# Kernel tuning notes

Measured on AMD Instinct MI355X. Metric: run time of the kernel, lower is better.

## Reference

```python
"""Hybrid autoregressive decoder trunk: 4 layers, YOCO-style dual path.

Layers 1..DEPTH//2 (path A) mix tokens with an S5 diagonal complex state-space layer.
The residual stream after the last A layer (after its second macaron FFN) is
compressed once into a multi-head-latent-attention latent, a decoupled rotary key and
the up-projected per-head keys/values. Every later layer (path B) attends causally to
that single shared K/V with its own query-side projections (DeepSeek-V3 style MLA).
Every layer: macaron half-step SwiGLU FFN -> [token mixer || 4-head memory
cross-attention] behind one combined input projection and one output projection ->
macaron half-step SwiGLU FFN, each sub-layer wrapped in sandwich RMSNorm.

Inputs:  x (BATCH, SEQ, D_MODEL) f32, mem (BATCH, 256, D_MODEL) f32,
         positions (BATCH, SEQ) int32, plus parameters.
Output:  (BATCH, SEQ, D_MODEL).
"""
import math
import jax, jax.numpy as jnp
from jax import lax

D_MODEL = 2048
BATCH = 4
SEQ = 4096
DEPTH = 4

N_A_LAYERS = DEPTH // 2
N_B_LAYERS = DEPTH - N_A_LAYERS
MIX_WIDTH = D_MODEL
N_MEM = 256
MEM_HEADS = 4
MEM_HEAD_DIM = 128
MEM_WIDTH = MEM_HEADS * MEM_HEAD_DIM
TOK_WIDTH = MIX_WIDTH - MEM_WIDTH
S5_GROUP = 16
S5_GROUPS = TOK_WIDTH // S5_GROUP
S5_STATE = 64
S5_DT_MIN = 1e-3
S5_DT_MAX = 1e-1
MLA_NOPE = 128
MLA_ROPE = 64
MLA_V = 128
MLA_HEADS = TOK_WIDTH // MLA_V
MLA_Q_RANK = 512
MLA_KV_RANK = 512
ROPE_THETA = 10000.0
D_FF = 5632
Q_BLOCK = 128
EPS = 1e-6


def rmsnorm(x, g):
    xf = x.astype(jnp.float32)
    y = xf * lax.rsqrt(jnp.mean(xf * xf, axis=-1, keepdims=True) + EPS)
    return (y * g.astype(jnp.float32)).astype(x.dtype)


def swiglu(h, w_gate, w_up, w_down):
    return (jax.nn.silu(h @ w_gate) * (h @ w_up)) @ w_down


def rope_tables(positions):
    inv_freq = ROPE_THETA ** (-jnp.arange(0, MLA_ROPE, 2, dtype=jnp.float32) / MLA_ROPE)
    ang = positions.astype(jnp.float32)[..., None] * inv_freq
    return jnp.cos(ang), jnp.sin(ang)


def apply_rope(t, cos, sin):
    half = t.shape[-1] // 2
    tf = t.astype(jnp.float32)
    t1, t2 = tf[..., :half], tf[..., half:]
    return jnp.concatenate([t1 * cos - t2 * sin, t1 * sin + t2 * cos], axis=-1).astype(t.dtype)


def s5_mix(u, lam_re, lam_im, b_re, b_im, c_re, c_im, d, log_dt, w_glu, b_glu):
    """S5 MIMO diagonal SSM per channel group, ZOH, associative scan, then GLU.
    u (B, S, TOK_WIDTH) -> (B, S, TOK_WIDTH)."""
    bsz, seq, _ = u.shape
    f32 = jnp.float32
    uf = u.astype(f32).reshape(bsz, seq, S5_GROUPS, S5_GROUP)
    lam = lax.complex(lam_re.astype(f32), lam_im.astype(f32))
    dt = jnp.exp(log_dt.astype(f32))[:, None]
    lam_bar = jnp.exp(lam * dt)
    b = lax.complex(b_re.astype(f32), b_im.astype(f32))
    b_bar = ((lam_bar - 1.0) / lam)[..., None] * b
    bu = jnp.einsum('gpc,bsgc->bsgp', b_bar, uf.astype(jnp.complex64))
    a = jnp.broadcast_to(lam_bar, bu.shape)

    def combine(left, right):
        a_l, b_l = left
        a_r, b_r = right
        return a_r * a_l, a_r * b_l + b_r

    _, states = lax.associative_scan(combine, (a, bu), axis=1)
    c = lax.complex(c_re.astype(f32), c_im.astype(f32))
    y = jnp.real(jnp.einsum('gcp,bsgp->bsgc', c, states)) + d.astype(f32).reshape(S5_GROUPS, S5_GROUP) * uf
    y = jax.nn.gelu(y.reshape(bsz, seq, TOK_WIDTH))
    y = y * jax.nn.sigmoid(y @ w_glu.astype(f32) + b_glu.astype(f32))
    return y.astype(u.dtype)


def shared_latent_kv(x, kv_in_norm, w_dkv, kv_norm, w_uk, w_uv, w_kr, cos, sin):
    """Compressed KV latent + decoupled rotary key, computed once for all B layers."""
    bsz, seq, _ = x.shape
    h = rmsnorm(x, kv_in_norm)
    c_kv = rmsnorm(h @ w_dkv, kv_norm)
    k_nope = (c_kv @ w_uk).reshape(bsz, seq, MLA_HEADS, MLA_NOPE)
    v = (c_kv @ w_uv).reshape(bsz, seq, MLA_HEADS, MLA_V)
    k_rope = apply_rope(h @ w_kr, cos, sin)
    return k_nope, k_rope, v


def mla_attend(q_nope, q_rope, k_nope, k_rope, v):
    """Causal MLA attention swept in 128-query blocks over the key prefix."""
    bsz, seq = q_nope.shape[0], q_nope.shape[1]
    scale = (MLA_NOPE + MLA_ROPE) ** -0.5
    outs = []
    for start in range(0, seq, Q_BLOCK):
        end = start + Q_BLOCK
        s = (jnp.einsum('bqhd,bkhd->bhqk', q_nope[:, start:end], k_nope[:, :end])
             + jnp.einsum('bqhr,bkr->bhqk', q_rope[:, start:end], k_rope[:, :end]))
        s = s.astype(jnp.float32) * scale
        qi = jnp.arange(start, end)[:, None]
        ki = jnp.arange(end)[None, :]
        s = jnp.where(ki <= qi, s, -jnp.inf)
        p = jax.nn.softmax(s, axis=-1).astype(v.dtype)
        outs.append(jnp.einsum('bhqk,bkhd->bqhd', p, v[:, :end]))
    o = jnp.concatenate(outs, axis=1)
    return o.reshape(bsz, seq, MLA_HEADS * MLA_V)


def mem_attend(q, mem_k, mem_v):
    """q (B, S, MEM_WIDTH); mem_k/mem_v (B, N_MEM, H, hd). Full attention over memory tokens."""
    bsz, seq, _ = q.shape
    qh = q.reshape(bsz, seq, MEM_HEADS, MEM_HEAD_DIM)
    s = jnp.einsum('bqhd,bkhd->bhqk', qh, mem_k).astype(jnp.float32) * (MEM_HEAD_DIM ** -0.5)
    p = jax.nn.softmax(s, axis=-1).astype(mem_v.dtype)
    return jnp.einsum('bhqk,bkhd->bqhd', p, mem_v).reshape(bsz, seq, MEM_WIDTH)


def setup_inputs(seed: int = 0) -> dict:
    key = jax.random.key(seed)
    ks = iter(jax.random.split(key, 40))
    f32 = jnp.float32

    def nrm(shape, fan_in):
        return jax.random.normal(next(ks), shape, f32) * (fan_in ** -0.5)

    def gain(shape):
        return 1.0 + 0.02 * jax.random.normal(next(ks), shape, f32)

    x = jax.random.normal(next(ks), (BATCH, SEQ, D_MODEL), f32)
    mem = jax.random.normal(next(ks), (BATCH, N_MEM, D_MODEL), f32)
    offset = jax.random.randint(next(ks), (BATCH, 1), 0, 1024, dtype=jnp.int32)
    positions = offset + jnp.arange(SEQ, dtype=jnp.int32)[None, :]

    n_idx = jnp.arange(S5_STATE, dtype=f32)[None, None, :]
    lam_re = -0.5 + 0.01 * jax.random.normal(next(ks), (N_A_LAYERS, S5_GROUPS, S5_STATE), f32)
    lam_im = math.pi * n_idx + 0.01 * jax.random.normal(next(ks), (N_A_LAYERS, S5_GROUPS, S5_STATE), f32)
    log_dt = jax.random.uniform(next(ks), (N_A_LAYERS, S5_GROUPS), f32,
                                math.log(S5_DT_MIN), math.log(S5_DT_MAX))

    return {
        'x': x,
        'mem': mem,
        'positions': positions,
        'norms': gain((DEPTH, 6, D_MODEL)),
        'ffn_w_gate': nrm((DEPTH, 2, D_MODEL, D_FF), D_MODEL),
        'ffn_w_up': nrm((DEPTH, 2, D_MODEL, D_FF), D_MODEL),
        'ffn_w_down': nrm((DEPTH, 2, D_FF, D_MODEL), D_FF),
        'w_out': nrm((DEPTH, MIX_WIDTH, D_MODEL), MIX_WIDTH),
        'mem_norm': gain((DEPTH, D_MODEL)),
        'mem_w_kv': nrm((DEPTH, D_MODEL, 2 * MEM_WIDTH), D_MODEL),
        'a_w_in': nrm((N_A_LAYERS, D_MODEL, TOK_WIDTH + MEM_WIDTH), D_MODEL),
        's5_lambda_re': lam_re,
        's5_lambda_im': lam_im,
        's5_b_re': nrm((N_A_LAYERS, S5_GROUPS, S5_STATE, S5_GROUP), 2 * S5_GROUP),
        's5_b_im': nrm((N_A_LAYERS, S5_GROUPS, S5_STATE, S5_GROUP), 2 * S5_GROUP),
        's5_c_re': nrm((N_A_LAYERS, S5_GROUPS, S5_GROUP, S5_STATE), 2 * S5_STATE),
        's5_c_im': nrm((N_A_LAYERS, S5_GROUPS, S5_GROUP, S5_STATE), 2 * S5_STATE),
        's5_d': jax.random.normal(next(ks), (N_A_LAYERS, TOK_WIDTH), f32),
        's5_log_dt': log_dt,
        's5_w_glu': nrm((N_A_LAYERS, TOK_WIDTH, TOK_WIDTH), TOK_WIDTH),
        's5_b_glu': 0.01 * jax.random.normal(next(ks), (N_A_LAYERS, TOK_WIDTH), f32),
        'b_w_in': nrm((N_B_LAYERS, D_MODEL, MLA_Q_RANK + MEM_WIDTH), D_MODEL),
        'mla_q_norm': gain((N_B_LAYERS, MLA_Q_RANK)),
        'mla_w_uq': nrm((N_B_LAYERS, MLA_Q_RANK, MLA_HEADS * (MLA_NOPE + MLA_ROPE)), MLA_Q_RANK),
        'kv_in_norm': gain((D_MODEL,)),
        'w_dkv': nrm((D_MODEL, MLA_KV_RANK), D_MODEL),
        'kv_norm': gain((MLA_KV_RANK,)),
        'w_uk': nrm((MLA_KV_RANK, MLA_HEADS * MLA_NOPE), MLA_KV_RANK),
        'w_uv': nrm((MLA_KV_RANK, MLA_HEADS * MLA_V), MLA_KV_RANK),
        'w_kr': nrm((D_MODEL, MLA_ROPE), D_MODEL),
    }


def reference(x, mem, positions, norms, ffn_w_gate, ffn_w_up, ffn_w_down, w_out,
              mem_norm, mem_w_kv, a_w_in, s5_lambda_re, s5_lambda_im, s5_b_re, s5_b_im,
              s5_c_re, s5_c_im, s5_d, s5_log_dt, s5_w_glu, s5_b_glu, b_w_in, mla_q_norm,
              mla_w_uq, kv_in_norm, w_dkv, kv_norm, w_uk, w_uv, w_kr):
    bsz, seq, _ = x.shape
    n_mem = mem.shape[1]
    cos, sin = rope_tables(positions)
    cos_h, sin_h = cos[:, :, None, :], sin[:, :, None, :]
    k_nope = k_rope = v_shared = None

    for l in range(DEPTH):
        if l == N_A_LAYERS:
            k_nope, k_rope, v_shared = shared_latent_kv(x, kv_in_norm, w_dkv, kv_norm,
                                                        w_uk, w_uv, w_kr, cos, sin)
        g = norms[l]
        h = rmsnorm(x, g[0])
        x = x + 0.5 * rmsnorm(swiglu(h, ffn_w_gate[l, 0], ffn_w_up[l, 0], ffn_w_down[l, 0]), g[1])

        mkv = rmsnorm(mem, mem_norm[l]) @ mem_w_kv[l]
        mem_k = mkv[..., :MEM_WIDTH].reshape(bsz, n_mem, MEM_HEADS, MEM_HEAD_DIM)
        mem_v = mkv[..., MEM_WIDTH:].reshape(bsz, n_mem, MEM_HEADS, MEM_HEAD_DIM)

        h = rmsnorm(x, g[2])
        if l < N_A_LAYERS:
            z = h @ a_w_in[l]
            tok = s5_mix(z[..., :TOK_WIDTH], s5_lambda_re[l], s5_lambda_im[l], s5_b_re[l],
                         s5_b_im[l], s5_c_re[l], s5_c_im[l], s5_d[l], s5_log_dt[l],
                         s5_w_glu[l], s5_b_glu[l])
            q_mem = z[..., TOK_WIDTH:]
        else:
            j = l - N_A_LAYERS
            z = h @ b_w_in[j]
            c_q = rmsnorm(z[..., :MLA_Q_RANK], mla_q_norm[j])
            q = (c_q @ mla_w_uq[j]).reshape(bsz, seq, MLA_HEADS, MLA_NOPE + MLA_ROPE)
            q_nope = q[..., :MLA_NOPE]
            q_rope = apply_rope(q[..., MLA_NOPE:], cos_h, sin_h)
            tok = mla_attend(q_nope, q_rope, k_nope, k_rope, v_shared)
            q_mem = z[..., MLA_Q_RANK:]
        mem_o = mem_attend(q_mem, mem_k, mem_v)
        o = jnp.concatenate([tok, mem_o], axis=-1) @ w_out[l]
        x = x + rmsnorm(o, g[3])

        h = rmsnorm(x, g[4])
        x = x + 0.5 * rmsnorm(swiglu(h, ffn_w_gate[l, 1], ffn_w_up[l, 1], ffn_w_down[l, 1]), g[5])
    return x
```

## Files before the change

kernel.hip:

```cpp
#include <hip/hip_runtime.h>
#include <cstdio>
#include <cstdint>

#ifndef MK_PER_PHASE
#define MK_PER_PHASE 0
#endif

#ifndef EN_MASK
#define EN_MASK 0xFFFF
#endif
#define EN(b) ((EN_MASK >> (b)) & 1)
constexpr int DM = 2048, BATCH = 4, SEQ = 4096, M = BATCH * SEQ, DEPTH = 4, NA = 2;
constexpr int NMEM = 256, MEMW = 512, TOKW = 1536, DFF = 5632;
constexpr int S5G = 96, S5P = 64, S5C = 16, S5T = 16, NCHUNK = M / S5T, CPB = SEQ / S5T;
constexpr int QRANK = 512, KVRANK = 512, NH = 12, DNOPE = 128, DROPE = 64, DQKH = 192, DVH = 128;
constexpr float EPS = 1e-6f;
constexpr int YGS = NCHUNK * 256;

#define GAS __attribute__((address_space(1)))
#define LAS __attribute__((address_space(3)))
typedef unsigned short bf16_t;
typedef short bf16x8 __attribute__((ext_vector_type(8)));
typedef short s16x4 __attribute__((ext_vector_type(4)));
typedef float f32x4 __attribute__((ext_vector_type(4)));
typedef float f32x2 __attribute__((ext_vector_type(2)));
typedef float f32x16 __attribute__((ext_vector_type(16)));
typedef unsigned u32x4 __attribute__((ext_vector_type(4)));
typedef unsigned u32x2 __attribute__((ext_vector_type(2)));

__device__ __forceinline__ unsigned cvt_pk_bf16(float lo, float hi) { unsigned r; asm volatile("v_cvt_pk_bf16_f32 %0, %1, %2" : "=v"(r) : "v"(lo), "v"(hi)); return r; }
__device__ __forceinline__ u32x4 pack8(f32x4 a, f32x4 b) { u32x4 w; w.x = cvt_pk_bf16(a[0], a[1]); w.y = cvt_pk_bf16(a[2], a[3]); w.z = cvt_pk_bf16(b[0], b[1]); w.w = cvt_pk_bf16(b[2], b[3]); return w; }
__device__ __forceinline__ float bf2f(unsigned short b) { return __uint_as_float(((unsigned)b) << 16); }
__device__ __forceinline__ void unpack8(u32x4 w, float* o) { o[0] = __uint_as_float(w.x << 16); o[1] = __uint_as_float(w.x & 0xffff0000u); o[2] = __uint_as_float(w.y << 16); o[3] = __uint_as_float(w.y & 0xffff0000u);
    o[4] = __uint_as_float(w.z << 16); o[5] = __uint_as_float(w.z & 0xffff0000u); o[6] = __uint_as_float(w.w << 16); o[7] = __uint_as_float(w.w & 0xffff0000u); }
__device__ __forceinline__ float fast_sigmoid(float v) { return __builtin_amdgcn_rcpf(1.0f + __builtin_amdgcn_exp2f(-1.4426950408889634f * v)); }
__device__ __forceinline__ float gelu_tanh(float v) { const float u = 0.7978845608028654f * (v + 0.044715f * v * v * v); const float t = 1.0f - 2.0f * __builtin_amdgcn_rcpf(__builtin_amdgcn_exp2f(2.885390081777927f * u) + 1.0f); return 0.5f * v * (1.0f + t); }

namespace pg8 {
constexpr int BM = 256, BK = 64, HALF = 128, HTB = HALF * BK * 2, STAGE_BYTES = 8 * HTB, NXCD = 8, WGM = 8;
__host__ __device__ __forceinline__ int lds_byte(int r, int c) { const int st = (r >> 4) * 2 + (c >> 5), rr = r & 15, cc = c & 31, ob = rr * 64 + cc * 2; return st * 1024 + (ob ^ (((ob >> 9) & 1) << 5)); }
__host__ __device__ __forceinline__ void stage_rc(int b, int& R, int& C) { const int st = b / 1024, sb = b % 1024, swz = sb ^ (((sb >> 9) & 1) << 5); R = (st >> 1) * 16 + swz / 64; C = (st & 1) * 32 + (swz % 64) / 2; }
__host__ __device__ __forceinline__ int perm32(int rho) { const int n = rho >> 4, i = rho & 15; return 8 * (i >> 2) + 4 * n + (i & 3); }

struct Unit { int pm, pn; };
struct Gemm { const bf16_t* A; const bf16_t* Bt; int K; int lda; int ldb; };

struct StaticOrder {
    int nM, nN, nwg, G, c;
    __device__ __forceinline__ void init(int nM_, int nN_, int G_, int c_) { nM = nM_; nN = nN_; nwg = nM * nN; G = G_; c = c_; }
    __device__ __forceinline__ bool next(int i, Unit& u) const {
        const long L = (long)i * G + c; if (L >= nwg) return false;
        int wgid = (int)L; { const int q = nwg / NXCD, r = nwg % NXCD, xcd = wgid % NXCD, off = wgid / NXCD; wgid = (xcd < r ? xcd * (q + 1) : r * (q + 1) + (xcd - r) * q) + off; }
        const int nig = WGM * nN, gid = wgid / nig, fm = gid * WGM, gsz = (nM - fm) < WGM ? (nM - fm) : WGM;
        u.pm = fm + ((wgid % nig) % gsz); u.pn = (wgid % nig) / gsz; return true;
    }
};
struct S5Order {
    int G, c;
    __device__ __forceinline__ bool next(int i, Unit& u) const { const int L = i * G + c; if (L >= S5G * 4) return false; u.pm = L; u.pn = L >> 2; return true; }
};
struct MemKvOrder {
    int G, c;
    __device__ __forceinline__ bool next(int i, Unit& u) const { const int L = i * G + c; if (L >= 64) return false; const int l = L >> 4, r = L & 15; u.pm = l * 4 + (r >> 2); u.pn = l * 4 + (r & 3); return true; }
};

struct EpiBf16 {
    static constexpr bool PERM = true;
    bf16_t* O; int ldc;
    __device__ __forceinline__ void operator()(const f32x4 (&acc)[2][2][4][2], const Unit& u, int wr, int wc, int fr, int fq) const {
        const int row0 = u.pm * BM + wr * 64 + fr, col0 = u.pn * BM + wc * 32 + 8 * fq;
#pragma unroll
        for (int ai = 0; ai < 2; ++ai)
#pragma unroll
            for (int m = 0; m < 4; ++m) { bf16_t* rowp = O + (size_t)(row0 + ai * HALF + m * 16) * ldc + col0;
#pragma unroll
                for (int bj = 0; bj < 2; ++bj) *(u32x4*)(rowp + bj * HALF) = pack8(acc[ai][bj][m][0], acc[ai][bj][m][1]); }
    }
};
struct EpiMemKv {
    static constexpr bool PERM = true;
    bf16_t* O;
    __device__ __forceinline__ void operator()(const f32x4 (&acc)[2][2][4][2], const Unit& u, int wr, int wc, int fr, int fq) const {
        const int row0 = u.pm * BM + wr * 64 + fr, col0 = (u.pn & 3) * BM + wc * 32 + 8 * fq;
#pragma unroll
        for (int ai = 0; ai < 2; ++ai)
#pragma unroll
            for (int m = 0; m < 4; ++m) { bf16_t* rowp = O + (size_t)(row0 + ai * HALF + m * 16) * 1024 + col0;
#pragma unroll
                for (int bj = 0; bj < 2; ++bj) *(u32x4*)(rowp + bj * HALF) = pack8(acc[ai][bj][m][0], acc[ai][bj][m][1]); }
    }
};
struct EpiSwiGLU {
    static constexpr bool PERM = true;
    bf16_t* O;
    __device__ __forceinline__ void operator()(const f32x4 (&acc)[2][2][4][2], const Unit& u, int wr, int wc, int fr, int fq) const {
        const int row0 = u.pm * BM + wr * 64 + fr, col0 = u.pn * HALF + wc * 32 + 8 * fq;
#pragma unroll
        for (int ai = 0; ai < 2; ++ai)
#pragma unroll
            for (int m = 0; m < 4; ++m) { bf16_t* rowp = O + (size_t)(row0 + ai * HALF + m * 16) * DFF + col0;
                f32x4 v0, v1;
#pragma unroll
                for (int j = 0; j < 4; ++j) { const float g0 = acc[ai][0][m][0][j], g1 = acc[ai][0][m][1][j]; v0[j] = g0 * fast_sigmoid(g0) * acc[ai][1][m][0][j]; v1[j] = g1 * fast_sigmoid(g1) * acc[ai][1][m][1][j]; }
                *(u32x4*)rowp = pack8(v0, v1); }
    }
};
struct EpiAin {
    static constexpr bool PERM = true;
    bf16_t* UH; bf16_t* QM;
    __device__ __forceinline__ void operator()(const f32x4 (&acc)[2][2][4][2], const Unit& u, int wr, int wc, int fr, int fq) const {
        const int row0 = u.pm * BM + wr * 64 + fr;
#pragma unroll
        for (int ai = 0; ai < 2; ++ai)
#pragma unroll
            for (int m = 0; m < 4; ++m) { const int row = row0 + ai * HALF + m * 16;
#pragma unroll
                for (int bj = 0; bj < 2; ++bj) { const int c0 = u.pn * BM + bj * HALF + wc * 32 + 8 * fq; const u32x4 w = pack8(acc[ai][bj][m][0], acc[ai][bj][m][1]);
                    if (u.pn < 6) *(u32x4*)(UH + ((size_t)(c0 >> 4) * NCHUNK + (row >> 4)) * 384 + (row & 15) * 16 + (c0 & 15)) = w;
                    else *(u32x4*)(QM + (size_t)row * MEMW + (c0 - TOKW)) = w; } }
    }
};
struct EpiS5State {
    static constexpr bool PERM = false;
    float* SE;
    __device__ __forceinline__ void operator()(const f32x4 (&acc)[2][2][4][2], const Unit& u, int wr, int wc, int fr, int fq) const {
        const int row0 = u.pm * BM + wr * 64 + fr, col0 = wc * 32 + 4 * fq;
#pragma unroll
        for (int ai = 0; ai < 2; ++ai)
#pragma unroll
            for (int m = 0; m < 4; ++m) { float* rowp = SE + (size_t)(row0 + ai * HALF + m * 16) * 128 + col0;
#pragma unroll
                for (int n = 0; n < 2; ++n) *(f32x4*)(rowp + n * 16) = acc[ai][0][m][n]; }
    }
};
struct EpiS5Out {
    static constexpr bool PERM = true;
    bf16_t* Y;
    __device__ __forceinline__ void operator()(const f32x4 (&acc)[2][2][4][2], const Unit& u, int wr, int wc, int fr, int fq) const {
        const int row0 = u.pm * BM + wr * 64 + fr, col0 = wc * 32 + 8 * fq;
#pragma unroll
        for (int ai = 0; ai < 2; ++ai)
#pragma unroll
            for (int m = 0; m < 4; ++m) { bf16_t* rowp = Y + (size_t)(row0 + ai * HALF + m * 16) * 256 + col0;
#pragma unroll
                for (int bj = 0; bj < 2; ++bj) { f32x4 v0, v1;
#pragma unroll
                    for (int j = 0; j < 4; ++j) { v0[j] = gelu_tanh(acc[ai][bj][m][0][j]); v1[j] = gelu_tanh(acc[ai][bj][m][1][j]); }
                    *(u32x4*)(rowp + bj * HALF) = pack8(v0, v1); } }
    }
};
struct EpiGlu {
    static constexpr bool PERM = true;
    const bf16_t* Y; const float* bias; bf16_t* CAT;
    __device__ __forceinline__ void operator()(const f32x4 (&acc)[2][2][4][2], const Unit& u, int wr, int wc, int fr, int fq) const {
        const int row0 = u.pm * BM + wr * 64 + fr;
#pragma unroll
        for (int bj = 0; bj < 2; ++bj) { const int c0 = u.pn * BM + bj * HALF + wc * 32 + 8 * fq;
            const f32x4 b0 = *(const f32x4*)(bias + c0), b1 = *(const f32x4*)(bias + c0 + 4);
#pragma unroll
            for (int ai = 0; ai < 2; ++ai)
#pragma unroll
                for (int m = 0; m < 4; ++m) { const int row = row0 + ai * HALF + m * 16;
                    const u32x4 yw = *(const u32x4*)(Y + (size_t)(c0 >> 4) * YGS + (size_t)(row >> 4) * 256 + (row & 15) * 16 + (c0 & 15));
                    float y[8]; unpack8(yw, y); f32x4 v0, v1;
#pragma unroll
                    for (int j = 0; j < 4; ++j) { v0[j] = y[j] * fast_sigmoid(acc[ai][bj][m][0][j] + b0[j]); v1[j] = y[4 + j] * fast_sigmoid(acc[ai][bj][m][1][j] + b1[j]); }
                    *(u32x4*)(CAT + (size_t)row * DM + c0) = pack8(v0, v1); } }
    }
};
__device__ __forceinline__ void ssq_partial(const f32x4 (&acc)[2][2][4][2], int ai, int m, float* SSQ, int row, int pn, int wc, int fq) {
    float s = 0.f;
#pragma unroll
    for (int bj = 0; bj < 2; ++bj)
#pragma unroll
        for (int n = 0; n < 2; ++n) { const f32x4 x = acc[ai][bj][m][n]; s += (x[0] * x[0] + x[1] * x[1]) + (x[2] * x[2] + x[3] * x[3]); }
    s += __shfl_xor(s, 16); s += __shfl_xor(s, 32);
    if (fq == 0) SSQ[(size_t)row * 8 + pn * 4 + wc] = s;
}
struct EpiBin {
    static constexpr bool PERM = true;
    bf16_t* CQ; float* SSQ; bf16_t* QM;
    __device__ __forceinline__ void operator()(const f32x4 (&acc)[2][2][4][2], const Unit& u, int wr, int wc, int fr, int fq) const {
        const int row0 = u.pm * BM + wr * 64 + fr;
#pragma unroll
        for (int ai = 0; ai < 2; ++ai)
#pragma unroll
            for (int m = 0; m < 4; ++m) { const int row = row0 + ai * HALF + m * 16;
                if (u.pn < 2) ssq_partial(acc, ai, m, SSQ, row, u.pn, wc, fq);
#pragma unroll
                for (int bj = 0; bj < 2; ++bj) { const int c0 = u.pn * BM + bj * HALF + wc * 32 + 8 * fq; const u32x4 w = pack8(acc[ai][bj][m][0], acc[ai][bj][m][1]);
                    if (u.pn < 2) *(u32x4*)(CQ + (size_t)row * QRANK + c0) = w; else *(u32x4*)(QM + (size_t)row * MEMW + (c0 - QRANK)) = w; } }
    }
};
__device__ __forceinline__ float rstd_from_ssq(const float* SSQ, int row) { const f32x4 a = *(const f32x4*)(SSQ + (size_t)row * 8), b = *(const f32x4*)(SSQ + (size_t)row * 8 + 4);
    return 1.0f / sqrtf(((a[0] + a[1]) + (a[2] + a[3]) + (b[0] + b[1]) + (b[2] + b[3])) * (1.0f / 512.0f) + EPS); }
__device__ __forceinline__ void rope_store(f32x4 t1, f32x4 t2, const float* cs, const float* sn, int row, int i0, bf16_t* dst  ) {
    const f32x4 c = *(const f32x4*)(cs + (size_t)row * 32 + i0), s = *(const f32x4*)(sn + (size_t)row * 32 + i0);
    const f32x4 o1 = t1 * c - t2 * s, o2 = t1 * s + t2 * c;
    u32x2 w1, w2; w1.x = cvt_pk_bf16(o1[0], o1[1]); w1.y = cvt_pk_bf16(o1[2], o1[3]); w2.x = cvt_pk_bf16(o2[0], o2[1]); w2.y = cvt_pk_bf16(o2[2], o2[3]);
    *(u32x2*)(dst + i0) = w1; *(u32x2*)(dst + 32 + i0) = w2;
}
struct EpiUq {
    static constexpr bool PERM = true;
    const float* SSQ; const float* cs; const float* sn; bf16_t* Q;
    __device__ __forceinline__ void operator()(const f32x4 (&acc)[2][2][4][2], const Unit& u, int wr, int wc, int fr, int fq) const {
        const int row0 = u.pm * BM + wr * 64 + fr;
#pragma unroll
        for (int ai = 0; ai < 2; ++ai)
#pragma unroll
            for (int m = 0; m < 4; ++m) { const int row = row0 + ai * HALF + m * 16; const float rs = rstd_from_ssq(SSQ, row);
#pragma unroll
                for (int bj = 0; bj < 2; ++bj) { const int c0 = u.pn * BM + bj * HALF + wc * 32 + 8 * fq; const int h = c0 / DQKH, j = c0 - h * DQKH;
                    const f32x4 a0 = acc[ai][bj][m][0] * rs, a1 = acc[ai][bj][m][1] * rs;
                    if (j < DNOPE) *(u32x4*)(Q + (size_t)row * (NH * DQKH) + c0) = pack8(a0, a1);
                    else rope_store(a0, a1, cs, sn, row, ((j - DNOPE) >> 3) * 4, Q + (size_t)row * (NH * DQKH) + h * DQKH + DNOPE); } }
    }
};
struct EpiDkv {
    static constexpr bool PERM = true;
    bf16_t* CKV; float* SSQ; const float* cs; const float* sn; bf16_t* KR;
    __device__ __forceinline__ void operator()(const f32x4 (&acc)[2][2][4][2], const Unit& u, int wr, int wc, int fr, int fq) const {
        const int row0 = u.pm * BM + wr * 64 + fr;
#pragma unroll
        for (int ai = 0; ai < 2; ++ai)
#pragma unroll
            for (int m = 0; m < 4; ++m) { const int row = row0 + ai * HALF + m * 16;
                if (u.pn < 2) { ssq_partial(acc, ai, m, SSQ, row, u.pn, wc, fq);
#pragma unroll
                    for (int bj = 0; bj < 2; ++bj) *(u32x4*)(CKV + (size_t)row * KVRANK + u.pn * BM + bj * HALF + wc * 32 + 8 * fq) = pack8(acc[ai][bj][m][0], acc[ai][bj][m][1]); }
                else if (wc < 2) rope_store(acc[ai][0][m][0], acc[ai][0][m][1], cs, sn, row, (wc * 4 + fq) * 4, KR + (size_t)row * DROPE); }
    }
};
struct EpiUkv {
    static constexpr bool PERM = true;
    const float* SSQ; bf16_t* KN; bf16_t* VV;
    __device__ __forceinline__ void operator()(const f32x4 (&acc)[2][2][4][2], const Unit& u, int wr, int wc, int fr, int fq) const {
        const int row0 = u.pm * BM + wr * 64 + fr; bf16_t* base = u.pn < 6 ? KN : VV; const int colt = (u.pn < 6 ? u.pn : u.pn - 6) * BM + wc * 32 + 8 * fq;
#pragma unroll
        for (int ai = 0; ai < 2; ++ai)
#pragma unroll
            for (int m = 0; m < 4; ++m) { const int row = row0 + ai * HALF + m * 16; const float rs = rstd_from_ssq(SSQ, row);
#pragma unroll
                for (int bj = 0; bj < 2; ++bj) *(u32x4*)(base + (size_t)row * TOKW + colt + bj * HALF) = pack8(acc[ai][bj][m][0] * rs, acc[ai][bj][m][1] * rs); }
    }
};

template <class Epi, class Sched, int AMODE = 0, bool ALIGN_EPI = true>
__device__ __forceinline__ void gemm_phase(LAS unsigned char* lds, const Gemm g, const Sched& S, const Epi& E) {
    int tid = threadIdx.x; asm volatile("" : "+v"(tid));
    const int wid = __builtin_amdgcn_readfirstlane(tid >> 6), lane = tid & 63, wr = wid >> 2, wc = wid & 3, fr = lane & 15, fq = lane >> 4;
    const int nt = g.K / BK;
    unsigned voffA[2], voffB[2];
#pragma unroll
    for (int i = 0; i < 2; ++i) { int R, C; stage_rc(tid * 16 + i * 8192, R, C); const int Rb = Epi::PERM ? ((R & ~31) + perm32(R & 31)) : R;
        if (AMODE == 0) voffA[i] = (unsigned)(R * g.lda + C) * 2u; else voffA[i] = (unsigned)((C >> 4) * YGS + (R >> 4) * 256 + (R & 15) * 16 + (C & 15)) * 2u;
        voffB[i] = (unsigned)(Rb * g.ldb + C) * 2u; }
    const size_t kstepA = AMODE == 0 ? (size_t)(BK * 2) : (size_t)4 * YGS * 2, kstepB = (size_t)(BK * 2);
    const size_t hstepA = AMODE == 0 ? (size_t)HALF * g.lda * 2 : (size_t)8 * 256 * 2, hstepB = (size_t)HALF * g.ldb * 2;
    const size_t tstepA = 2 * hstepA, tstepB = 2 * hstepB;
    const unsigned ldsw = (unsigned)wid * 1024u;
    const int aoff = lds_byte(wr * 64 + fr, fq * 8), boff = lds_byte(wc * 32 + fr, fq * 8);
#define PG8_SA(b, h) (((b) * 2 + (h)) * HTB)
#define PG8_SB(b, h) ((4 + (b) * 2 + (h)) * HTB)
#define PG8_STAGE(bufoff, gbase, voff) do { _Pragma("unroll") for (int _i = 0; _i < 2; ++_i) \
        __builtin_amdgcn_global_load_lds((const unsigned*)((const char*)(gbase) + (voff)[_i]), (LAS unsigned*)(lds + (bufoff) + ldsw + _i * 8192), 16, 0, 0); } while (0)
#define PG8_LDA(dst, b, h) do { _Pragma("unroll") for (int m = 0; m < 4; ++m) _Pragma("unroll") for (int k = 0; k < 2; ++k) dst[m][k] = *(const LAS bf16x8*)(lds + PG8_SA(b, h) + aoff + m * 2048 + k * 1024); } while (0)
#define PG8_LDB(dst, b, h) do { _Pragma("unroll") for (int n = 0; n < 2; ++n) _Pragma("unroll") for (int k = 0; k < 2; ++k) dst[n][k] = *(const LAS bf16x8*)(lds + PG8_SB(b, h) + boff + n * 2048 + k * 1024); } while (0)
#define PG8_MMA(ai, bj, At, Bt) do { __builtin_amdgcn_s_setprio(1); _Pragma("unroll") for (int m = 0; m < 4; ++m) _Pragma("unroll") for (int n = 0; n < 2; ++n) _Pragma("unroll") for (int k = 0; k < 2; ++k) \
        acc[ai][bj][m][n] = __builtin_amdgcn_mfma_f32_16x16x32_bf16(Bt[n][k], At[m][k], acc[ai][bj][m][n], 0, 0, 0); __builtin_amdgcn_s_setprio(0); } while (0)
#define PG8_WAIT_V(n) asm volatile("s_waitcnt vmcnt(" #n ")" ::: "memory")
#define PG8_WAIT_L(n) asm volatile("s_waitcnt lgkmcnt(" #n ")" ::: "memory")
#define PG8_BAR __builtin_amdgcn_s_barrier()
#define PG8_SCHED __builtin_amdgcn_sched_barrier(0)
    Unit cur, nxt; int ui = 0;
    if (!S.next(0, cur)) return;
    f32x4 acc[2][2][4][2];
#pragma unroll
    for (int a = 0; a < 2; ++a)
#pragma unroll
        for (int b = 0; b < 2; ++b)
#pragma unroll
            for (int m = 0; m < 4; ++m)
#pragma unroll
                for (int n = 0; n < 2; ++n) acc[a][b][m][n] = (f32x4){0.f, 0.f, 0.f, 0.f};
    bf16x8 At[4][2], B0[2][2], B1[2][2];
    const char* cA = (const char*)g.A + (size_t)cur.pm * tstepA; const char* cB = (const char*)g.Bt + (size_t)cur.pn * tstepB;
    PG8_STAGE(PG8_SB(0, 0), cB, voffB); PG8_STAGE(PG8_SB(0, 1), cB + hstepB, voffB); PG8_STAGE(PG8_SA(0, 0), cA, voffA); PG8_STAGE(PG8_SA(0, 1), cA + hstepA, voffA);
    if (wr == 1) PG8_BAR;
    PG8_WAIT_V(2); PG8_BAR;
    PG8_STAGE(PG8_SB(1, 0), cB + kstepB, voffB); PG8_STAGE(PG8_SA(1, 0), cA + kstepA, voffA); PG8_STAGE(PG8_SB(1, 1), cB + hstepB + kstepB, voffB);
    PG8_WAIT_V(6); PG8_BAR;
    for (;;) {
        const bool has_next = S.next(ui + 1, nxt);
        const char* nA = has_next ? (const char*)g.A + (size_t)nxt.pm * tstepA : cA; const char* nB = has_next ? (const char*)g.Bt + (size_t)nxt.pn * tstepB : cB;
        for (int t = 0; t < nt; t += 2) {
            const bool last = (t == nt - 2);
            const char* a1 = cA + (size_t)(t + 1) * kstepA;
            const char* a2 = last ? nA : cA + (size_t)(t + 2) * kstepA; const char* b2 = last ? nB : cB + (size_t)(t + 2) * kstepB;
            const char* a3 = a2 + kstepA; const char* b3 = b2 + kstepB;
            PG8_LDB(B0, 0, 0); PG8_LDB(B1, 0, 1); PG8_SCHED; PG8_LDA(At, 0, 0); PG8_STAGE(PG8_SA(1, 1), a1 + hstepA, voffA);
            PG8_WAIT_V(8); PG8_WAIT_L(0); PG8_BAR; PG8_MMA(0, 0, At, B0); PG8_MMA(0, 1, At, B1); PG8_BAR; PG8_SCHED;
            PG8_LDA(At, 0, 1); PG8_STAGE(PG8_SB(0, 0), b2, voffB); PG8_STAGE(PG8_SB(0, 1), b2 + hstepB, voffB); PG8_STAGE(PG8_SA(0, 0), a2, voffA);
            PG8_WAIT_V(8); PG8_WAIT_L(0); PG8_BAR; PG8_MMA(1, 0, At, B0); PG8_MMA(1, 1, At, B1); PG8_BAR; PG8_SCHED;
            PG8_LDB(B0, 1, 0); PG8_LDB(B1, 1, 1); PG8_SCHED; PG8_LDA(At, 1, 0); PG8_STAGE(PG8_SA(0, 1), a2 + hstepA, voffA);
            PG8_WAIT_V(8); PG8_WAIT_L(0); PG8_BAR; PG8_MMA(0, 0, At, B0); PG8_MMA(0, 1, At, B1); PG8_BAR; PG8_SCHED;
            PG8_LDA(At, 1, 1); PG8_STAGE(PG8_SB(1, 0), b3, voffB); PG8_STAGE(PG8_SB(1, 1), b3 + hstepB, voffB); PG8_STAGE(PG8_SA(1, 0), a3, voffA);
            PG8_WAIT_V(8); PG8_WAIT_L(0); PG8_BAR; PG8_MMA(1, 0, At, B0); PG8_MMA(1, 1, At, B1); PG8_BAR; PG8_SCHED;
        }
        if constexpr (ALIGN_EPI) { if (wr == 0) PG8_BAR; }
        E(acc, cur, wr, wc, fr, fq);
        if (!has_next) break;
#pragma unroll
        for (int a = 0; a < 2; ++a)
#pragma unroll
            for (int b = 0; b < 2; ++b)
#pragma unroll
                for (int m = 0; m < 4; ++m)
#pragma unroll
                    for (int n = 0; n < 2; ++n) acc[a][b][m][n] = (f32x4){0.f, 0.f, 0.f, 0.f};
        cur = nxt; cA = nA; cB = nB; ++ui;
        if constexpr (ALIGN_EPI) { if (wr == 1) PG8_BAR; }
    }
    PG8_WAIT_V(0);
    if constexpr (!ALIGN_EPI) { if (wr == 0) PG8_BAR; }
    PG8_BAR;
#undef PG8_SA
#undef PG8_SB
#undef PG8_STAGE
#undef PG8_LDA
#undef PG8_LDB
#undef PG8_MMA
#undef PG8_WAIT_V
#undef PG8_WAIT_L
#undef PG8_BAR
#undef PG8_SCHED
}
}

namespace att {
#define SBAR() __builtin_amdgcn_sched_barrier(0)
__device__ __forceinline__ int v_st(int k, int c) { const int kk = (k & ~0xC) | ((k & 4) << 1) | ((k & 8) >> 1); return ((kk >> 3) * 4 + (c >> 5)) * 512 + ((kk & 7) * 32 + (c & 31)) * 2; }
__device__ __forceinline__ int v_rd_base(int lane) { return ((lane & 3) << 3) | (((lane >> 2) & 3) << 6) | (((lane >> 4) & 1) << 5) | (((lane >> 5) & 1) << 8); }
constexpr int v_rd_off(int d0, int ks, int half) { return d0 * 512 + ks * 4096 + half * 2048; }
__device__ __forceinline__ int crow(int r, int hi) { return (r & 3) + 8 * (r >> 2) + 4 * hi; }
constexpr int SHM_V = 64 * 128 * 2;
__device__ __forceinline__ void mask_tile(f32x16& p0, f32x16& p1, int dq) {
    const float NEG = -__builtin_inff();
#pragma unroll
    for (int r = 0; r < 16; ++r) { const int c = (r & 3) + 8 * (r >> 2); if (dq - c < 0) p0[r] = NEG; if (dq - c - 32 < 0) p1[r] = NEG; }
}
__device__ __forceinline__ void partialSM(f32x16& p0, f32x16& p1, float& m_reg, float& mn, float& alpha, const float C2  ) {
    float pmax = p0[0];
#pragma unroll
    for (int r = 1; r < 16; ++r) pmax = fmaxf(pmax, p0[r]);
#pragma unroll
    for (int r = 0; r < 16; ++r) pmax = fmaxf(pmax, p1[r]);
    { auto rr = __builtin_amdgcn_permlane32_swap(__float_as_uint(pmax), __float_as_uint(pmax), false, false); pmax = fmaxf(__uint_as_float(rr[0]), __uint_as_float(rr[1])); }
    if (__builtin_expect(__all((pmax - m_reg) * C2 <= 11.5f), 1)) { mn = m_reg; alpha = 1.f; }
    else { mn = fmaxf(m_reg, pmax); alpha = __builtin_amdgcn_exp2f((m_reg - mn) * C2); m_reg = mn; }
    const float mnL = -mn * C2;
#pragma unroll
    for (int r = 0; r < 16; ++r) p0[r] = fmaf(p0[r], C2, mnL);
#pragma unroll
    for (int r = 0; r < 16; ++r) p1[r] = fmaf(p1[r], C2, mnL);
#pragma unroll
    for (int r = 0; r < 16; ++r) p0[r] = __builtin_amdgcn_exp2f(p0[r]);
}
__device__ __forceinline__ void finishSM(f32x16& p0, f32x16& p1, float alpha, float& l_reg, bf16x8& pa0, bf16x8& pa1, bf16x8& pa2, bf16x8& pa3) {
#pragma unroll
    for (int r = 0; r < 16; ++r) p1[r] = __builtin_amdgcn_exp2f(p1[r]);
    float ps = 0;
#pragma unroll
    for (int r = 0; r < 16; ++r) ps += p0[r];
#pragma unroll
    for (int r = 0; r < 16; ++r) ps += p1[r];
    { auto rr = __builtin_amdgcn_permlane32_swap(__float_as_uint(ps), __float_as_uint(ps), false, false); ps = __uint_as_float(rr[0]) + __uint_as_float(rr[1]); }
    l_reg = l_reg * alpha + ps;
#define PK4(P, B_, OUT) do { unsigned a0 = cvt_pk_bf16(P[B_+0], P[B_+1]), a1 = cvt_pk_bf16(P[B_+2], P[B_+3]); \
        unsigned b0 = cvt_pk_bf16(P[B_+4], P[B_+5]), b1 = cvt_pk_bf16(P[B_+6], P[B_+7]); \
        auto r0 = __builtin_amdgcn_permlane32_swap(a0, b0, false, false); auto r1 = __builtin_amdgcn_permlane32_swap(a1, b1, false, false); \
        u32x4 w = {r0[0], r1[0], r0[1], r1[1]}; OUT = *reinterpret_cast<bf16x8*>(&w); } while (0)
    PK4(p0, 0, pa0); PK4(p0, 8, pa1); PK4(p1, 0, pa2); PK4(p1, 8, pa3);
#undef PK4
}
template <int KB, int DQK>
__device__ __forceinline__ void qkt(f32x16& p0, f32x16& p1, const LAS unsigned char* K_lds, int r32, int hi, const bf16x8* qr) {
    constexpr int KROW = DQK * 2, SHM_K = 64 * KROW;
    p0 = f32x16{}; p1 = f32x16{};
    const int sw = (r32 & 7) << 4;
#pragma unroll
    for (int d0 = 0; d0 < DQK / 16; ++d0) { const LAS unsigned char* a = K_lds + KB * SHM_K + r32 * KROW + ((d0 * 32 + hi * 16) ^ sw);
        const bf16x8 b0 = *(const LAS bf16x8*)a, b1 = *(const LAS bf16x8*)(a + 32 * KROW);
        p0 = __builtin_amdgcn_mfma_f32_32x32x16_bf16(b0, qr[d0], p0, 0, 0, 0);
        p1 = __builtin_amdgcn_mfma_f32_32x32x16_bf16(b1, qr[d0], p1, 0, 0, 0); }
}
template <int VB>
__device__ __forceinline__ void pv_tile(f32x16* o, int vb0, bf16x8 pa0, bf16x8 pa1, bf16x8 pa2, bf16x8 pa3) {
#define TRRD(dst, off) asm volatile("ds_read_b64_tr_b16 %0, %1 offset:%2" : "=&v"(dst) : "v"(vb0), "i"(off) : "memory")
#define PV_D0(d0) do { s16x4 l0, l1, l2, l3, h0, h1, h2, h3; constexpr int b_ = VB * SHM_V + v_rd_off(d0, 0, 0); \
        TRRD(l0, b_); TRRD(h0, b_ + 2048); TRRD(l1, b_ + 4096); TRRD(h1, b_ + 6144); TRRD(l2, b_ + 8192); TRRD(h2, b_ + 10240); TRRD(l3, b_ + 12288); TRRD(h3, b_ + 14336); \
        asm volatile("s_waitcnt lgkmcnt(0)" ::: "memory"); SBAR(); \
        o[d0] = __builtin_amdgcn_mfma_f32_32x32x16_bf16(pa0, (bf16x8){l0[0], l0[1], l0[2], l0[3], h0[0], h0[1], h0[2], h0[3]}, o[d0], 0, 0, 0); \
        o[d0] = __builtin_amdgcn_mfma_f32_32x32x16_bf16(pa1, (bf16x8){l1[0], l1[1], l1[2], l1[3], h1[0], h1[1], h1[2], h1[3]}, o[d0], 0, 0, 0); \
        o[d0] = __builtin_amdgcn_mfma_f32_32x32x16_bf16(pa2, (bf16x8){l2[0], l2[1], l2[2], l2[3], h2[0], h2[1], h2[2], h2[3]}, o[d0], 0, 0, 0); \
        o[d0] = __builtin_amdgcn_mfma_f32_32x32x16_bf16(pa3, (bf16x8){l3[0], l3[1], l3[2], l3[3], h3[0], h3[1], h3[2], h3[3]}, o[d0], 0, 0, 0); } while (0)
    PV_D0(0); PV_D0(1); PV_D0(2); PV_D0(3);
#undef PV_D0
#undef TRRD
}
template <int DQK, bool CAUSAL>
__device__ __forceinline__ void attn_unit(LAS unsigned char* lds, const bf16_t* Q, int ldq, const bf16_t* Kn, int ldk, const bf16_t* Kr, int ldkr, const bf16_t* V, int ldv,
                                          bf16_t* O, int ldo, int q0, int NT, float C2) {
    constexpr int KROW = DQK * 2, SHM_K = 64 * KROW, ND = DQK / 16;
    int tid = threadIdx.x; asm volatile("" : "+v"(tid));
    const int wid = __builtin_amdgcn_readfirstlane(tid >> 6), lane = tid & 63, r32 = lane & 31, hi = lane >> 5;
    LAS unsigned char* V_lds = lds; LAS unsigned char* K_lds = lds + 2 * SHM_V;
    LAS float* ws = (LAS float*)(lds + 2 * SHM_V + 2 * SHM_K) + wid * 64; LAS float* li_l = ws; LAS float* al_l = ws + 32;
    bf16x8 qr[ND];
#pragma unroll
    for (int d0 = 0; d0 < ND; ++d0) qr[d0] = *(const bf16x8*)(Q + (size_t)(wid * 32 + r32) * ldq + d0 * 16 + hi * 8);
    float m_reg = -1e30f, l_reg = 0.f; f32x16 o[4] = {};
    const int sr = tid >> 4, sc = (tid & 15) * 8, vst0 = v_st(sr, sc), vst1 = v_st(32 + sr, sc);
    const int kws0 = sr * KROW + ((sc * 2) ^ ((sr & 7) << 4)), kws1 = kws0 + 32 * KROW;
    const int rr_ = tid >> 3, rc_ = (tid & 7) * 8, kwsr = rr_ * KROW + ((256 + rc_ * 2) ^ ((rr_ & 7) << 4));
    const int vb0 = (int)(unsigned)(uintptr_t)V_lds + v_rd_base(lane);
    const int qlo = q0 + wid * 32, qm = qlo + r32 - 4 * hi;
    bf16x8 st_v0, st_v1, st_k0, st_k1, st_kr;
#define ATT_LOAD(t) do { const int kb_ = (t) * 64; \
        st_v0 = *(const bf16x8*)(V + (size_t)(kb_ + sr) * ldv + sc); st_v1 = *(const bf16x8*)(V + (size_t)(kb_ + 32 + sr) * ldv + sc); \
        st_k0 = *(const bf16x8*)(Kn + (size_t)(kb_ + sr) * ldk + sc); st_k1 = *(const bf16x8*)(Kn + (size_t)(kb_ + 32 + sr) * ldk + sc); \
        if constexpr (DQK == 192) st_kr = *(const bf16x8*)(Kr + (size_t)(kb_ + rr_) * ldkr + rc_); } while (0)
#define ATT_WRITE(BUF) do { *(LAS bf16x8*)(V_lds + (BUF) * SHM_V + vst0) = st_v0; *(LAS bf16x8*)(V_lds + (BUF) * SHM_V + vst1) = st_v1; \
        *(LAS bf16x8*)(K_lds + (BUF) * SHM_K + kws0) = st_k0; *(LAS bf16x8*)(K_lds + (BUF) * SHM_K + kws1) = st_k1; \
        if constexpr (DQK == 192) *(LAS bf16x8*)(K_lds + (BUF) * SHM_K + kwsr) = st_kr; } while (0)
#define ATT_STEP(BUF, t) do { \
        ATT_WRITE(BUF); __syncthreads(); \
        if ((t) + 1 < NT) ATT_LOAD((t) + 1); \
        f32x16 p0, p1; qkt<BUF, DQK>(p0, p1, K_lds, r32, hi, qr); \
        if constexpr (CAUSAL) { const int kb_ = (t) * 64; if (kb_ + 63 > qlo) mask_tile(p0, p1, qm - kb_); } \
        float mn, alpha; partialSM(p0, p1, m_reg, mn, alpha, C2); \
        if (__any(alpha < 1.f)) { if (hi == 0) al_l[r32] = alpha; asm volatile("s_waitcnt lgkmcnt(0)" ::: "memory"); \
            _Pragma("unroll") for (int d_ = 0; d_ < 4; ++d_) _Pragma("unroll") for (int r = 0; r < 16; ++r) o[d_][r] *= al_l[crow(r, hi)]; } \
        bf16x8 pa0, pa1, pa2, pa3; finishSM(p0, p1, alpha, l_reg, pa0, pa1, pa2, pa3); SBAR(); \
        pv_tile<BUF>(o, vb0, pa0, pa1, pa2, pa3); } while (0)
    ATT_LOAD(0);
    for (int t = 0; t < NT; t += 2) { ATT_STEP(0, t); ATT_STEP(1, t + 1); }
#undef ATT_LOAD
#undef ATT_WRITE
#undef ATT_STEP
    if (hi == 0) li_l[r32] = l_reg; asm volatile("s_waitcnt lgkmcnt(0)" ::: "memory");
    float rli[16];
#pragma unroll
    for (int r = 0; r < 16; ++r) rli[r] = __builtin_amdgcn_rcpf(li_l[crow(r, hi)]);
    bf16_t* Ow = O + (size_t)(wid * 32) * ldo;
#pragma unroll
    for (int r = 0; r < 16; ++r) { const int orow = crow(r, hi);
#pragma unroll
        for (int d0 = 0; d0 < 4; ++d0) { const float v = o[d0][r] * rli[r]; const float vn = __shfl_xor(v, 1);
            if ((r32 & 1) == 0) *(unsigned*)(Ow + (size_t)orow * ldo + d0 * 32 + r32) = cvt_pk_bf16(v, vn); } }
    __syncthreads();
}
#undef SBAR
__constant__ unsigned char MLA_BINS[16][8] = {
    {0x0F, 0x08, 0xFF, 0xFF, 0xFF, 0xFF, 0xFF, 0xFF}, {0x1F, 0x18, 0x00, 0xFF, 0xFF, 0xFF, 0xFF, 0xFF}, {0x2F, 0x09, 0xFF, 0xFF, 0xFF, 0xFF, 0xFF, 0xFF}, {0x0E, 0x19, 0xFF, 0xFF, 0xFF, 0xFF, 0xFF, 0xFF},
    {0x1E, 0x29, 0x10, 0xFF, 0xFF, 0xFF, 0xFF, 0xFF}, {0x2E, 0x0A, 0xFF, 0xFF, 0xFF, 0xFF, 0xFF, 0xFF}, {0x0D, 0x1A, 0xFF, 0xFF, 0xFF, 0xFF, 0xFF, 0xFF}, {0x1D, 0x2A, 0x20, 0xFF, 0xFF, 0xFF, 0xFF, 0xFF},
    {0x2D, 0x0B, 0xFF, 0xFF, 0xFF, 0xFF, 0xFF, 0xFF}, {0x0C, 0x1B, 0xFF, 0xFF, 0xFF, 0xFF, 0xFF, 0xFF}, {0x1C, 0x2B, 0xFF, 0xFF, 0xFF, 0xFF, 0xFF, 0xFF}, {0x2C, 0x28, 0x03, 0xFF, 0xFF, 0xFF, 0xFF, 0xFF},
    {0x07, 0x17, 0x06, 0x01, 0xFF, 0xFF, 0xFF, 0xFF}, {0x27, 0x16, 0x05, 0x13, 0xFF, 0xFF, 0xFF, 0xFF}, {0x26, 0x15, 0x25, 0x23, 0x11, 0xFF, 0xFF, 0xFF}, {0x04, 0x14, 0x24, 0x02, 0x12, 0x22, 0x21, 0xFF}};
}

constexpr size_t MiB = 1u << 20;
constexpr size_t al256(size_t x) { return (x + 255) & ~(size_t)255; }
constexpr size_t WS_CTL = 0, CTL_ZERO_BYTES = 64 * 1024;
constexpr size_t SZ_GU = (size_t)2 * DFF * DM * 2, SZ_DN = (size_t)DM * DFF * 2;
constexpr size_t WS_GU = 1 * MiB, WS_DN = WS_GU + 8 * SZ_GU, WS_WOUT = WS_DN + 8 * SZ_DN;
constexpr size_t WS_MEMW = WS_WOUT + (size_t)4 * DM * DM * 2;
constexpr size_t WS_AIN = WS_MEMW + (size_t)4 * 1024 * DM * 2;
constexpr size_t WS_GLU = WS_AIN + (size_t)2 * DM * DM * 2;
constexpr size_t WS_BIN = WS_GLU + (size_t)2 * TOKW * TOKW * 2;
constexpr size_t WS_UQ = WS_BIN + (size_t)2 * 1024 * DM * 2;
constexpr size_t WS_DKV = WS_UQ + (size_t)2 * NH * DQKH * QRANK * 2;
constexpr size_t WS_UKV = WS_DKV + (size_t)768 * DM * 2;
constexpr size_t WS_TF = WS_UKV + (size_t)3072 * KVRANK * 2;
constexpr size_t WS_GM = WS_TF + (size_t)2 * S5G * 256 * 384 * 2;
constexpr size_t WS_L16 = WS_GM + (size_t)2 * S5G * 256 * 256 * 2;
constexpr size_t WS_COS = WS_L16 + (size_t)2 * S5G * S5P * 2 * 4, WS_SIN = WS_COS + (size_t)M * 32 * 4;
constexpr size_t WS_MEMN = WS_SIN + (size_t)M * 32 * 4;
constexpr size_t WS_MKV = WS_MEMN + (size_t)4 * 1024 * DM * 2;
constexpr size_t WS_HB = WS_MKV + (size_t)4 * 1024 * 1024 * 2;
constexpr size_t WS_FB = WS_HB + (size_t)M * DM * 2;
constexpr size_t WS_CAT = WS_FB + (size_t)M * DM * 2;
constexpr size_t WS_QMEM = WS_CAT + (size_t)M * DM * 2;
constexpr size_t WS_HKV = WS_QMEM + (size_t)M * MEMW * 2;
constexpr size_t WS_CKV = WS_HKV + (size_t)M * DM * 2;
constexpr size_t WS_SSQ = WS_CKV + (size_t)M * KVRANK * 2;
constexpr size_t WS_KR = WS_SSQ + (size_t)2 * M * 8 * 4;
constexpr size_t WS_KN = WS_KR + (size_t)M * DROPE * 2, WS_VV = WS_KN + (size_t)M * TOKW * 2;
constexpr size_t WS_ACT = WS_VV + (size_t)M * TOKW * 2;
constexpr size_t WS_UH = WS_ACT;
constexpr size_t WS_SEND = WS_UH + (size_t)S5G * NCHUNK * 384 * 2;
constexpr size_t WS_Y = WS_SEND + (size_t)S5G * NCHUNK * 128 * 4;
constexpr size_t WS_CQ = WS_ACT, WS_Q = WS_CQ + (size_t)M * QRANK * 2;
constexpr size_t WS_END = WS_ACT + (size_t)M * DFF * 2;
static_assert(WS_Y + (size_t)S5G * NCHUNK * 256 * 2 <= WS_END && WS_Q + (size_t)M * NH * DQKH * 2 <= WS_END, "mixer scratch fits the activation buffer");
static_assert(WS_END <= (size_t)1408 * MiB, "d_ws map");

constexpr int NWAVES = 8;
constexpr int RING_OFF = 0, RING_BYTES = 131072;
constexpr int LDSCTL_OFF = RING_BYTES, MISC_OFF = LDSCTL_OFF + 320;
constexpr int LDS_BYTES = 147456;

typedef GAS unsigned gu32;
#define RLX_AGENT __ATOMIC_RELAXED, __HIP_MEMORY_SCOPE_AGENT
#define LDS_WAIT() asm volatile("s_waitcnt lgkmcnt(0)" ::: "memory")
#define VM_WAIT() asm volatile("s_waitcnt vmcnt(0)" ::: "memory")
__device__ __forceinline__ unsigned f2bf(float f) { unsigned u = __builtin_bit_cast(unsigned, f); return (u + 0x7fffu + ((u >> 16) & 1u)) >> 16; }
__device__ __forceinline__ unsigned pk2(float lo, float hi) { return f2bf(lo) | (f2bf(hi) << 16); }

#define XB_TMO      128
#define XB_XCNT(j)  (256  + 64 * (j))
#define XB_XSUB(j)  (1280 + 64 * (j))
#define XB_XGEN(j)  (2304 + 64 * (j))
#define XB_TOP      3328
#define XB_TOPGEN   3392
#define XCD_BAR_WORDS 3456
#define XB_SPIN_CAP (1u << 18)
__device__ __forceinline__ unsigned xb_ld(unsigned* p)              { return __hip_atomic_load(p, __ATOMIC_RELAXED, __HIP_MEMORY_SCOPE_AGENT); }
__device__ __forceinline__ unsigned xb_add(unsigned* p, unsigned v) { return __hip_atomic_fetch_add(p, v, __ATOMIC_RELAXED, __HIP_MEMORY_SCOPE_AGENT); }
__device__ __forceinline__ unsigned xb_xcc_id() { return (unsigned)__builtin_amdgcn_s_getreg((3 << 11) | 20) & 0xFu; }
#define XB_SPIN(cond, bar) do { unsigned _sp = 0; while (cond) { __builtin_amdgcn_s_sleep(1); \
    if ((++_sp & 255u) == 0u) { if (xb_ld(&(bar)[XB_TMO])) break; if (_sp > XB_SPIN_CAP) { atomicAdd(&(bar)[XB_TMO], 1u); break; } } } } while (0)
struct XcdBarrier { unsigned* bar; unsigned x; volatile LAS unsigned* st; };
__device__ __forceinline__ XcdBarrier xcd_barrier_post(unsigned* bar, volatile LAS unsigned* st) {
    XcdBarrier b; b.bar = bar; b.x = xb_xcc_id(); b.st = st;
    if (threadIdx.x == 0) (void)xb_add(&bar[XB_XCNT(b.x)], 1u);
    return b;
}
__device__ __forceinline__ void xcd_barrier_complete(unsigned* bar, unsigned x, unsigned& nloc, unsigned& nx) {
    const unsigned G = gridDim.x * gridDim.y * gridDim.z;
    unsigned sum, cnt, mine, sp = 0u;
    for (;;) {
        sum = 0u; cnt = 0u; mine = 0u;
#pragma unroll
        for (unsigned j = 0; j < 16; ++j) { const unsigned c = xb_ld(&bar[XB_XCNT(j)]); sum += c; cnt += (c > 0u) ? 1u : 0u; mine = (j == x) ? c : mine; }
        if (sum == G) break;
        __builtin_amdgcn_s_sleep(1);
        if ((++sp & 255u) == 0u) { if (xb_ld(&bar[XB_TMO])) break; if (sp > XB_SPIN_CAP) { atomicAdd(&bar[XB_TMO], 1u); break; } }
    }
    nloc = mine > 0u ? mine : 1u; nx = cnt > 0u ? cnt : 1u;
}
__device__ __forceinline__ void xcd_barrier(const XcdBarrier& b) {
    asm volatile("s_waitcnt vmcnt(0)" ::: "memory");
    __syncthreads();
    if (threadIdx.x == 0) {
        unsigned* bar = b.bar;
        __builtin_amdgcn_s_waitcnt(0);
        unsigned nloc = b.st[0], nx = b.st[1];
        if (nloc == 0u) { xcd_barrier_complete(bar, b.x, nloc, nx); b.st[0] = nloc; b.st[1] = nx; }
        const unsigned old = xb_add(&bar[XB_XSUB(b.x)], 1u);
        const unsigned gen = old / nloc;
        if (old + 1u == (gen + 1u) * nloc) {
            __builtin_amdgcn_fence(__ATOMIC_RELEASE, "agent");
            asm volatile("s_waitcnt vmcnt(0)" ::: "memory");
            const unsigned og = xb_add(&bar[XB_TOP], 1u);
            const unsigned tg = og / nx;
            if (og + 1u == (tg + 1u) * nx) xb_add(&bar[XB_TOPGEN], 1u);
            else XB_SPIN(xb_ld(&bar[XB_TOPGEN]) == tg, bar);
            __builtin_amdgcn_fence(__ATOMIC_ACQUIRE, "agent");
            xb_add(&bar[XB_XGEN(b.x)], 1u);
            asm volatile("s_waitcnt vmcnt(0)" ::: "memory");
        } else {
            XB_SPIN(xb_ld(&bar[XB_XGEN(b.x)]) == gen, bar);
            __builtin_amdgcn_fence(__ATOMIC_ACQUIRE, "agent");
            asm volatile("s_waitcnt vmcnt(0)" ::: "memory");
        }
    }
    __syncthreads();
}

struct Args { const float* in[30]; float* out; unsigned char* wsp; int ph_lo, ph_hi; };
struct Frame {
    LAS unsigned char* lds;
    int tid, lane, wave, vcu, G;
};
__device__ __forceinline__ float wave_sum(float v) {
#pragma unroll
    for (int o = 1; o < 64; o <<= 1) v += __shfl_xor(v, o);
    return v;
}
__device__ __forceinline__ void sincos_d(double a, float& s, float& c) {
    const double n = __builtin_rint(a * 0.63661977236758134308); const double r = __builtin_fma(-n, 1.57079632679489661923, a) - n * 6.123233995736766e-17;
    const double r2 = r * r;
    const double sp = r * (1.0 + r2 * (-1.0 / 6 + r2 * (1.0 / 120 + r2 * (-1.0 / 5040 + r2 * (1.0 / 362880 + r2 * (-1.0 / 39916800 + r2 * (1.0 / 6227020800.0)))))));
    const double cp = 1.0 + r2 * (-0.5 + r2 * (1.0 / 24 + r2 * (-1.0 / 720 + r2 * (1.0 / 40320 + r2 * (-1.0 / 3628800 + r2 * (1.0 / 479001600.0 + r2 * (-1.0 / 87178291200.0)))))));
    const int q = (int)((long long)n & 3);
    const double ss = (q & 1) ? cp : sp, cc = (q & 1) ? sp : cp;
    s = (float)((q & 2) ? -ss : ss); c = (float)(((q + 1) & 2) ? -cc : cc);
}

enum { MAP_PLAIN = 0, MAP_GATE = 1, MAP_UP = 2, MAP_ROPE64 = 3, MAP_UQ = 4 };
__device__ __forceinline__ int rope_pos(int d) { const int half = d >> 5, i = d & 31; return 8 * (i >> 2) + 4 * half + (i & 3); }
__device__ __forceinline__ int map_row(int mode, int n) {
    if (mode == MAP_GATE) return (n >> 7) * 256 + (n & 127);
    if (mode == MAP_UP) return (n >> 7) * 256 + 128 + (n & 127);
    if (mode == MAP_ROPE64) return rope_pos(n);
    if (mode == MAP_UQ) { const int h = n / DQKH, j = n - h * DQKH; return j < DNOPE ? n : h * DQKH + DNOPE + rope_pos(j - DNOPE); }
    return n;
}
__device__ __forceinline__ void transpose_item(const float* W, int K, int N, bf16_t* WT, int ldo, int row_off, int mode, const float* kgain, LAS float* scr, int item, int lane) {
    const int nblk = N / 32, kb = item / nblk, nb = item % nblk, k0 = 64 * kb, n0 = 32 * nb;
#pragma unroll 8
    for (int i = 0; i < 32; ++i) { const int kk = 2 * i + (lane >> 5); scr[kk * 33 + (lane & 31)] = W[(size_t)(k0 + kk) * N + n0 + (lane & 31)]; }
    LDS_WAIT(); asm volatile("" ::: "memory");
    const int c = lane & 7;
    float gk[8];
#pragma unroll
    for (int e = 0; e < 8; ++e) gk[e] = kgain ? kgain[k0 + 8 * c + e] : 1.0f;
#pragma unroll
    for (int j = 0; j < 4; ++j) { const int n = (lane >> 3) + 8 * j; const LAS float* s = scr + (8 * c) * 33 + n;
        u32x4 o; o.x = pk2(s[0 * 33] * gk[0], s[1 * 33] * gk[1]); o.y = pk2(s[2 * 33] * gk[2], s[3 * 33] * gk[3]); o.z = pk2(s[4 * 33] * gk[4], s[5 * 33] * gk[5]); o.w = pk2(s[6 * 33] * gk[6], s[7 * 33] * gk[7]);
        *(GAS u32x4*)(WT + (size_t)(row_off + map_row(mode, n0 + n)) * ldo + k0 + 8 * c) = o; }
    LDS_WAIT(); asm volatile("" ::: "memory");
}
__device__ __forceinline__ void rms_row_to_bf16(const float* xrow, const float* gain, bf16_t* orow, int lane) {
    f32x4 v[8]; float s = 0.f;
#pragma unroll
    for (int j = 0; j < 4; ++j) { v[2 * j] = *(const f32x4*)(xrow + j * 512 + lane * 8); v[2 * j + 1] = *(const f32x4*)(xrow + j * 512 + lane * 8 + 4); }
#pragma unroll
    for (int j = 0; j < 8; ++j) s += (v[j][0] * v[j][0] + v[j][1] * v[j][1]) + (v[j][2] * v[j][2] + v[j][3] * v[j][3]);
    const float rstd = 1.0f / sqrtf(wave_sum(s) * (1.0f / DM) + EPS);
#pragma unroll
    for (int j = 0; j < 4; ++j) { const f32x4 g0 = *(const f32x4*)(gain + j * 512 + lane * 8), g1 = *(const f32x4*)(gain + j * 512 + lane * 8 + 4);
        *(u32x4*)(orow + j * 512 + lane * 8) = pack8(v[2 * j] * rstd * g0, v[2 * j + 1] * rstd * g1); }
}
__device__ __forceinline__ void s5_precompute_item(const Args& a, unsigned char* ws, LAS unsigned char* lds, int la, int g, int tid) {
    LAS float* lp_re = (LAS float*)lds;
    LAS float* lp_im = lp_re + 17 * 64;
    LAS float* bb_re = lp_im + 17 * 64;
    LAS float* bb_im = bb_re + 64 * 16;
    LAS float* cc_re = bb_im + 64 * 16;
    LAS float* cc_im = cc_re + 16 * 64;
    LAS float* km = cc_im + 16 * 64;
    LAS float* dd = km + 16 * 256;
    const float* lam_re = a.in[11] + (size_t)(la * S5G + g) * S5P; const float* lam_im = a.in[12] + (size_t)(la * S5G + g) * S5P;
    const float* b_re = a.in[13] + (size_t)(la * S5G + g) * S5P * S5C; const float* b_im = a.in[14] + (size_t)(la * S5G + g) * S5P * S5C;
    const float* c_re = a.in[15] + (size_t)(la * S5G + g) * S5C * S5P; const float* c_im = a.in[16] + (size_t)(la * S5G + g) * S5C * S5P;
    const float* dvec = a.in[17] + (size_t)la * TOKW + g * S5C;
    const float dt = expf(a.in[18][la * S5G + g]);
    if (tid < 64) { const int p = tid; const float lr = lam_re[p], li = lam_im[p];
        const double ad = (double)lr * (double)dt, bd = (double)li * (double)dt;
        for (int j = 0; j <= 16; ++j) { float s, c; sincos_d(bd * j, s, c); const float mag = expf((float)(ad * j)); lp_re[j * 64 + p] = mag * c; lp_im[j * 64 + p] = mag * s; }
        float sb, cb, sh, ch; sincos_d(bd, sb, cb); sincos_d(0.5 * bd, sh, ch); (void)ch;
        const float af = (float)ad; const float em1 = af * (1.f + af * (0.5f + af * (1.f / 6 + af * (1.f / 24 + af * (1.f / 120 + af * (1.f / 720))))));
        const float xr = em1 * cb - 2.f * sh * sh, xi = (em1 + 1.f) * sb;
        const float den = 1.f / (lr * lr + li * li); const float cr = (xr * lr + xi * li) * den, ci = (xi * lr - xr * li) * den;
        for (int c = 0; c < 16; ++c) { const float br = b_re[p * 16 + c], bi = b_im[p * 16 + c]; bb_re[p * 16 + c] = cr * br - ci * bi; bb_im[p * 16 + c] = cr * bi + ci * br; }
        float* l16 = (float*)(ws + WS_L16) + ((size_t)(la * S5G + g) * S5P + p) * 2; l16[0] = lp_re[16 * 64 + p]; l16[1] = lp_im[16 * 64 + p];
    }
    for (int i = tid; i < 1024; i += 512) { cc_re[i] = c_re[i]; cc_im[i] = c_im[i]; }
    if (tid < 16) dd[tid] = dvec[tid];
    __syncthreads();
    for (int e = tid; e < 4096; e += 512) { const int j = e >> 8, co = (e >> 4) & 15, ci = e & 15; float s = 0.f;
        for (int p = 0; p < 64; ++p) { const float zr = cc_re[co * 64 + p] * lp_re[j * 64 + p] - cc_im[co * 64 + p] * lp_im[j * 64 + p], zi = cc_re[co * 64 + p] * lp_im[j * 64 + p] + cc_im[co * 64 + p] * lp_re[j * 64 + p];
            s += zr * bb_re[p * 16 + ci] - zi * bb_im[p * 16 + ci]; }
        km[e] = s; }
    __syncthreads();
    bf16_t* TF = (bf16_t*)(ws + WS_TF) + ((size_t)(la * S5G + g) * 256) * 384;
    for (int pc = tid; pc < 256 * 48; pc += 512) { const int n = pc / 48, k0 = (pc % 48) * 8, to = n >> 4, co = n & 15; float v[8];
        if (k0 < 256) { const int ti = k0 >> 4, ci0 = k0 & 15, j = to - ti;
#pragma unroll
            for (int e = 0; e < 8; ++e) v[e] = j >= 0 ? km[(j * 16 + co) * 16 + ci0 + e] + ((j == 0 && ci0 + e == co) ? dd[co] : 0.f) : 0.f; }
        else { const int im = k0 >= 320, p0 = (k0 - 256) & 63;
#pragma unroll
            for (int e = 0; e < 8; ++e) { const int p = p0 + e; const float cr = cc_re[co * 64 + p], ci = cc_im[co * 64 + p], lr = lp_re[(to + 1) * 64 + p], li = lp_im[(to + 1) * 64 + p];
                v[e] = im ? -(cr * li + ci * lr) : (cr * lr - ci * li); } }
        u32x4 o; o.x = pk2(v[0], v[1]); o.y = pk2(v[2], v[3]); o.z = pk2(v[4], v[5]); o.w = pk2(v[6], v[7]);
        *(GAS u32x4*)(TF + (size_t)n * 384 + k0) = o; }
    bf16_t* GMo = (bf16_t*)(ws + WS_GM) + ((size_t)(la * S5G + g) * 256) * 256;
    for (int pc = tid; pc < 256 * 32; pc += 512) { const int q = pc >> 5, k0 = (pc & 31) * 8, t = k0 >> 4, c0 = k0 & 15; float v[8];
        if (q < 128) { const int p = q & 63, im = q >> 6; const float lr = lp_re[(15 - t) * 64 + p], li = lp_im[(15 - t) * 64 + p];
#pragma unroll
            for (int e = 0; e < 8; ++e) { const float br = bb_re[p * 16 + c0 + e], bi = bb_im[p * 16 + c0 + e]; v[e] = im ? (lr * bi + li * br) : (lr * br - li * bi); } }
        else {
#pragma unroll
            for (int e = 0; e < 8; ++e) v[e] = 0.f; }
        u32x4 o; o.x = pk2(v[0], v[1]); o.y = pk2(v[2], v[3]); o.z = pk2(v[4], v[5]); o.w = pk2(v[6], v[7]);
        *(GAS u32x4*)(GMo + (size_t)q * 256 + k0) = o; }
    __syncthreads();
}
__device__ __forceinline__ void p0_prologue(const Args& a, Frame& F) {
    unsigned char* ws = a.wsp;
    for (int it = F.vcu; it < NA * S5G; it += F.G) s5_precompute_item(a, ws, F.lds, it / S5G, it % S5G, F.tid);
    LAS float* scr = (LAS float*)(F.lds + RING_OFF + F.wave * 16384);
    const int gw = F.vcu * NWAVES + F.wave, NGW = F.G * NWAVES;
    constexpr int I_FF = (DM / 64) * (DFF / 32), I_DN = (DFF / 64) * (DM / 32), I_WO = (DM / 64) * (DM / 32), I_MK = (DM / 64) * (1024 / 32), I_AI = I_WO, I_GL = (TOKW / 64) * (TOKW / 32),
                  I_BI = I_MK, I_UQ = (QRANK / 64) * (NH * DQKH / 32), I_DK = (DM / 64) * (KVRANK / 32), I_KR = (DM / 64) * (DROPE / 32), I_UK = (KVRANK / 64) * (TOKW / 32);
    constexpr int NITEMS = 8 * I_FF * 2 + 8 * I_DN + 4 * I_WO + 4 * I_MK + 2 * I_AI + 2 * I_GL + 2 * I_BI + 2 * I_UQ + I_DK + I_KR + 2 * I_UK;
    for (int it = gw; it < NITEMS; it += NGW) {
        int r = it;
        if (r < 8 * I_FF) { const int f = r / I_FF; transpose_item(a.in[4] + (size_t)f * DM * DFF, DM, DFF, (bf16_t*)(ws + WS_GU + f * SZ_GU), DM, 0, MAP_GATE, nullptr, scr, r % I_FF, F.lane); continue; } r -= 8 * I_FF;
        if (r < 8 * I_FF) { const int f = r / I_FF; transpose_item(a.in[5] + (size_t)f * DM * DFF, DM, DFF, (bf16_t*)(ws + WS_GU + f * SZ_GU), DM, 0, MAP_UP, nullptr, scr, r % I_FF, F.lane); continue; } r -= 8 * I_FF;
        if (r < 8 * I_DN) { const int f = r / I_DN; transpose_item(a.in[6] + (size_t)f * DFF * DM, DFF, DM, (bf16_t*)(ws + WS_DN + f * SZ_DN), DFF, 0, MAP_PLAIN, nullptr, scr, r % I_DN, F.lane); continue; } r -= 8 * I_DN;
        if (r < 4 * I_WO) { const int f = r / I_WO; transpose_item(a.in[7] + (size_t)f * DM * DM, DM, DM, (bf16_t*)(ws + WS_WOUT) + (size_t)f * DM * DM, DM, 0, MAP_PLAIN, nullptr, scr, r % I_WO, F.lane); continue; } r -= 4 * I_WO;
        if (r < 4 * I_MK) { const int f = r / I_MK; transpose_item(a.in[9] + (size_t)f * DM * 1024, DM, 1024, (bf16_t*)(ws + WS_MEMW) + (size_t)f * 1024 * DM, DM, 0, MAP_PLAIN, nullptr, scr, r % I_MK, F.lane); continue; } r -= 4 * I_MK;
        if (r < 2 * I_AI) { const int f = r / I_AI; transpose_item(a.in[10] + (size_t)f * DM * DM, DM, DM, (bf16_t*)(ws + WS_AIN) + (size_t)f * DM * DM, DM, 0, MAP_PLAIN, nullptr, scr, r % I_AI, F.lane); continue; } r -= 2 * I_AI;
        if (r < 2 * I_GL) { const int f = r / I_GL; transpose_item(a.in[19] + (size_t)f * TOKW * TOKW, TOKW, TOKW, (bf16_t*)(ws + WS_GLU) + (size_t)f * TOKW * TOKW, TOKW, 0, MAP_PLAIN, nullptr, scr, r % I_GL, F.lane); continue; } r -= 2 * I_GL;
        if (r < 2 * I_BI) { const int f = r / I_BI; transpose_item(a.in[21] + (size_t)f * DM * 1024, DM, 1024, (bf16_t*)(ws + WS_BIN) + (size_t)f * 1024 * DM, DM, 0, MAP_PLAIN, nullptr, scr, r % I_BI, F.lane); continue; } r -= 2 * I_BI;
        if (r < 2 * I_UQ) { const int f = r / I_UQ; transpose_item(a.in[23] + (size_t)f * QRANK * NH * DQKH, QRANK, NH * DQKH, (bf16_t*)(ws + WS_UQ) + (size_t)f * NH * DQKH * QRANK, QRANK, 0, MAP_UQ, a.in[22] + f * QRANK, scr, r % I_UQ, F.lane); continue; } r -= 2 * I_UQ;
        if (r < I_DK) { transpose_item(a.in[25], DM, KVRANK, (bf16_t*)(ws + WS_DKV), DM, 0, MAP_PLAIN, nullptr, scr, r, F.lane); continue; } r -= I_DK;
        if (r < I_KR) { transpose_item(a.in[29], DM, DROPE, (bf16_t*)(ws + WS_DKV), DM, KVRANK, MAP_ROPE64, nullptr, scr, r, F.lane); continue; } r -= I_KR;
        if (r < I_UK) { transpose_item(a.in[27], KVRANK, TOKW, (bf16_t*)(ws + WS_UKV), KVRANK, 0, MAP_PLAIN, a.in[26], scr, r, F.lane); continue; } r -= I_UK;
        transpose_item(a.in[28], KVRANK, TOKW, (bf16_t*)(ws + WS_UKV), KVRANK, TOKW, MAP_PLAIN, a.in[26], scr, r, F.lane);
    }
    for (int m = gw; m < M; m += NGW) rms_row_to_bf16(a.in[0] + (size_t)m * DM, a.in[3], (bf16_t*)(ws + WS_HB) + (size_t)m * DM, F.lane);
    for (int m = gw; m < 4 * 1024; m += NGW) { const int l = m >> 10, r = m & 1023; rms_row_to_bf16(a.in[1] + (size_t)r * DM, a.in[8] + l * DM, (bf16_t*)(ws + WS_MEMN) + (size_t)m * DM, F.lane); }
    const int* pos = (const int*)a.in[2];
    for (int e = (F.vcu * 512 + F.tid); e < M * 32; e += F.G * 512) { const int tok = e >> 5, i = e & 31;
        const double inv = exp2(-(double)(2 * i) * (13.287712379549449 / 64.0));
        float s, c; sincos_d((double)pos[tok] * inv, s, c); ((float*)(ws + WS_COS))[e] = c; ((float*)(ws + WS_SIN))[e] = s; }
}
__device__ __forceinline__ void thin_phase(Frame& F, const bf16_t* fsrc, const float* xsrc, float* xdst, const float* gpost, float scale, const float* gnext, bf16_t* hb, const float* gkv, bf16_t* hkv) {
    const int gw = F.vcu * NWAVES + F.wave, NGW = F.G * NWAVES, lane = F.lane;
    for (int m = gw; m < M; m += NGW) {
        const bf16_t* fr = fsrc + (size_t)m * DM; const float* xr = xsrc + (size_t)m * DM; float* xo = xdst + (size_t)m * DM;
        float f[32]; f32x4 x[8];
#pragma unroll
        for (int j = 0; j < 4; ++j) { unpack8(*(const u32x4*)(fr + j * 512 + lane * 8), f + 8 * j); x[2 * j] = *(const f32x4*)(xr + j * 512 + lane * 8); x[2 * j + 1] = *(const f32x4*)(xr + j * 512 + lane * 8 + 4); }
        float s = 0.f;
#pragma unroll
        for (int j = 0; j < 32; ++j) s += f[j] * f[j];
        const float rf = scale / sqrtf(wave_sum(s) * (1.0f / DM) + EPS);
        float s2 = 0.f;
#pragma unroll
        for (int j = 0; j < 4; ++j) { const f32x4 g0 = *(const f32x4*)(gpost + j * 512 + lane * 8), g1 = *(const f32x4*)(gpost + j * 512 + lane * 8 + 4);
#pragma unroll
            for (int e = 0; e < 4; ++e) { x[2 * j][e] += f[8 * j + e] * rf * g0[e]; x[2 * j + 1][e] += f[8 * j + 4 + e] * rf * g1[e]; }
            *(f32x4*)(xo + j * 512 + lane * 8) = x[2 * j]; *(f32x4*)(xo + j * 512 + lane * 8 + 4) = x[2 * j + 1];
            s2 += (x[2 * j][0] * x[2 * j][0] + x[2 * j][1] * x[2 * j][1]) + (x[2 * j][2] * x[2 * j][2] + x[2 * j][3] * x[2 * j][3]);
            s2 += (x[2 * j + 1][0] * x[2 * j + 1][0] + x[2 * j + 1][1] * x[2 * j + 1][1]) + (x[2 * j + 1][2] * x[2 * j + 1][2] + x[2 * j + 1][3] * x[2 * j + 1][3]); }
        const float rx = 1.0f / sqrtf(wave_sum(s2) * (1.0f / DM) + EPS);
        if (gnext) {
#pragma unroll
            for (int j = 0; j < 4; ++j) { const f32x4 g0 = *(const f32x4*)(gnext + j * 512 + lane * 8), g1 = *(const f32x4*)(gnext + j * 512 + lane * 8 + 4);
                *(u32x4*)(hb + (size_t)m * DM + j * 512 + lane * 8) = pack8(x[2 * j] * rx * g0, x[2 * j + 1] * rx * g1); } }
        if (gkv) {
#pragma unroll
            for (int j = 0; j < 4; ++j) { const f32x4 g0 = *(const f32x4*)(gkv + j * 512 + lane * 8), g1 = *(const f32x4*)(gkv + j * 512 + lane * 8 + 4);
                *(u32x4*)(hkv + (size_t)m * DM + j * 512 + lane * 8) = pack8(x[2 * j] * rx * g0, x[2 * j + 1] * rx * g1); } }
    }
}
__device__ __forceinline__ void s5_scan_phase(Frame& F, unsigned char* ws, int la) {
    const int gw = F.vcu * NWAVES + F.wave, NGW = F.G * NWAVES, p = F.lane;
    const float* SE = (const float*)(ws + WS_SEND); bf16_t* UH = (bf16_t*)(ws + WS_UH);
    for (int it = gw; it < BATCH * S5G; it += NGW) { const int b = it / S5G, g = it % S5G;
        const float* l16 = (const float*)(ws + WS_L16) + ((size_t)(la * S5G + g) * S5P + p) * 2; const float ar = l16[0], ai = l16[1];
        float hr = 0.f, hi = 0.f; const size_t row0 = (size_t)g * NCHUNK + (size_t)b * CPB;
        for (int k0 = 0; k0 < CPB; k0 += 16) { float sr[16], si[16];
#pragma unroll
            for (int k = 0; k < 16; ++k) { sr[k] = SE[(row0 + k0 + k) * 128 + p]; si[k] = SE[(row0 + k0 + k) * 128 + 64 + p]; }
#pragma unroll
            for (int k = 0; k < 16; ++k) { bf16_t* u = UH + (row0 + k0 + k) * 384 + 256; u[p] = (bf16_t)f2bf(hr); u[64 + p] = (bf16_t)f2bf(hi);
                const float nr = ar * hr - ai * hi + sr[k], ni = ar * hi + ai * hr + si[k]; hr = nr; hi = ni; } }
    }
}

__global__ void __launch_bounds__(NWAVES * 64, 2) trunk_fwd(Args args) {
    extern __shared__ __attribute__((aligned(16))) unsigned char lds_raw[];
    Frame F;
    F.lds = (LAS unsigned char*)lds_raw;
    F.tid = threadIdx.x; F.lane = F.tid & 63; F.wave = __builtin_amdgcn_readfirstlane(F.tid >> 6);
    F.G = gridDim.x; { const int bx = blockIdx.x; F.vcu = (F.G % 8 == 0) ? (bx % 8) * (F.G / 8) + bx / 8 : bx; }
    GAS unsigned char* wsg = (GAS unsigned char*)args.wsp;
#define ws ((unsigned char*)wsg)
    volatile LAS unsigned* MISC = (volatile LAS unsigned*)(F.lds + MISC_OFF);
    for (int u = F.tid; u < (LDS_BYTES - LDSCTL_OFF) / 4; u += NWAVES * 64) ((LAS unsigned*)(F.lds + LDSCTL_OFF))[u] = 0u;
    __syncthreads();
    if (!MK_PER_PHASE) (void)xcd_barrier_post((unsigned*)(ws + WS_CTL) + 1024, MISC + 8);
    const int lo = args.ph_lo, hi = args.ph_hi; int pid = 0;
#define PH_ON() (pid >= lo && pid < hi)
#define PH_FRESH() do { int t_ = threadIdx.x; asm volatile("" : "+v"(t_)); F.tid = t_; F.lane = t_ & 63; F.wave = __builtin_amdgcn_readfirstlane(t_ >> 6); wsg = (GAS unsigned char*)args.wsp; asm volatile("" : "+s"(wsg)); } while (0)
#define PH_END() do { if (!MK_PER_PHASE && pid >= lo && pid + 1 < hi) { XcdBarrier bar_; bar_.bar = (unsigned*)(ws + WS_CTL) + 1024; bar_.x = xb_xcc_id(); bar_.st = (volatile LAS unsigned*)(F.lds + MISC_OFF) + 8; xcd_barrier(bar_); } ++pid; PH_FRESH(); } while (0)
#define bx ((int)blockIdx.x)
#define X (args.out)
#define HB ((bf16_t*)(ws + WS_HB))
#define FB ((bf16_t*)(ws + WS_FB))
#define ACT ((bf16_t*)(ws + WS_ACT))
#define CAT ((bf16_t*)(ws + WS_CAT))
#define QMEM ((bf16_t*)(ws + WS_QMEM))

    if (EN(0) && PH_ON()) p0_prologue(args, F);
    PH_END();
    if (EN(1) && PH_ON()) { pg8::Gemm g{(const bf16_t*)(ws + WS_MEMN), (const bf16_t*)(ws + WS_MEMW), DM, DM, DM}; pg8::MemKvOrder S{F.G, bx}; pg8::EpiMemKv E{(bf16_t*)(ws + WS_MKV)};
        pg8::gemm_phase<pg8::EpiMemKv, pg8::MemKvOrder>(F.lds + RING_OFF, g, S, E); }
    PH_END();

    for (int hl = 0; hl < 2 * DEPTH; ++hl) {
        const int l = hl >> 1, s = hl & 1, ff = l * 2 + s;
#define gl (args.in[3] + (size_t)l * 6 * DM)
        if (EN(2) && PH_ON()) { pg8::Gemm g{HB, (const bf16_t*)(ws + WS_GU + ff * SZ_GU), DM, DM, DM}; pg8::StaticOrder S; S.init(M / 256, 2 * DFF / 256, F.G, bx); pg8::EpiSwiGLU E{ACT};
            pg8::gemm_phase<pg8::EpiSwiGLU, pg8::StaticOrder>(F.lds + RING_OFF, g, S, E); }
        PH_END();
        if (EN(3) && PH_ON()) { pg8::Gemm g{ACT, (const bf16_t*)(ws + WS_DN + ff * SZ_DN), DFF, DFF, DFF}; pg8::StaticOrder S; S.init(M / 256, DM / 256, F.G, bx); pg8::EpiBf16 E{FB, DM};
            pg8::gemm_phase<pg8::EpiBf16, pg8::StaticOrder>(F.lds + RING_OFF, g, S, E); }
        PH_END();
        if (EN(4) && PH_ON()) { const float* xsrc = (hl == 0) ? args.in[0] : X;
            const float* gnext = s == 0 ? gl + 2 * DM : (l + 1 < DEPTH ? args.in[3] + (size_t)(l + 1) * 6 * DM : nullptr);
            const float* gkv = (s == 1 && l == NA - 1) ? args.in[24] : nullptr;
            thin_phase(F, FB, xsrc, X, gl + (s == 0 ? 1 : 5) * DM, 0.5f, gnext, HB, gkv, (bf16_t*)(ws + WS_HKV)); }
        PH_END();
        if (s == 0) {
#define MK ((const bf16_t*)(ws + WS_MKV) + (size_t)l * 1024 * 1024)
            if (l < NA) {
                if (EN(5) && PH_ON()) { pg8::Gemm g{HB, (const bf16_t*)(ws + WS_AIN) + (size_t)l * DM * DM, DM, DM, DM}; pg8::StaticOrder S; S.init(M / 256, DM / 256, F.G, bx); pg8::EpiAin E{(bf16_t*)(ws + WS_UH), QMEM};
                    pg8::gemm_phase<pg8::EpiAin, pg8::StaticOrder>(F.lds + RING_OFF, g, S, E); }
                PH_END();
                if (EN(6) && PH_ON()) { pg8::Gemm g{(const bf16_t*)(ws + WS_UH), (const bf16_t*)(ws + WS_GM) + (size_t)l * S5G * 256 * 256, 256, 384, 256}; pg8::S5Order S{F.G, bx}; pg8::EpiS5State E{(float*)(ws + WS_SEND)};
                    pg8::gemm_phase<pg8::EpiS5State, pg8::S5Order>(F.lds + RING_OFF, g, S, E); }
                PH_END();
                if (EN(7) && PH_ON()) s5_scan_phase(F, ws, l);
                PH_END();
                if (EN(6) && PH_ON()) { pg8::Gemm g{(const bf16_t*)(ws + WS_UH), (const bf16_t*)(ws + WS_TF) + (size_t)l * S5G * 256 * 384, 384, 384, 384}; pg8::S5Order S{F.G, bx}; pg8::EpiS5Out E{(bf16_t*)(ws + WS_Y)};
                    pg8::gemm_phase<pg8::EpiS5Out, pg8::S5Order>(F.lds + RING_OFF, g, S, E); }
                PH_END();
                if (EN(8) && PH_ON()) { pg8::Gemm g{(const bf16_t*)(ws + WS_Y), (const bf16_t*)(ws + WS_GLU) + (size_t)l * TOKW * TOKW, TOKW, 0, TOKW}; pg8::StaticOrder S; S.init(M / 256, TOKW / 256, F.G, bx);
                    pg8::EpiGlu E{(const bf16_t*)(ws + WS_Y), args.in[20] + (size_t)l * TOKW, CAT};
                    pg8::gemm_phase<pg8::EpiGlu, pg8::StaticOrder, 1>(F.lds + RING_OFF, g, S, E); }
            } else {
                const int j = l - NA;
                if (EN(9) && PH_ON()) { pg8::Gemm g{HB, (const bf16_t*)(ws + WS_BIN) + (size_t)j * 1024 * DM, DM, DM, DM}; pg8::StaticOrder S; S.init(M / 256, 1024 / 256, F.G, bx);
                    pg8::EpiBin E{(bf16_t*)(ws + WS_CQ), (float*)(ws + WS_SSQ), QMEM};
                    pg8::gemm_phase<pg8::EpiBin, pg8::StaticOrder>(F.lds + RING_OFF, g, S, E); }
                PH_END();
                if (EN(9) && PH_ON()) { pg8::Gemm g{(const bf16_t*)(ws + WS_CQ), (const bf16_t*)(ws + WS_UQ) + (size_t)j * NH * DQKH * QRANK, QRANK, QRANK, QRANK}; pg8::StaticOrder S; S.init(M / 256, NH * DQKH / 256, F.G, bx);
                    pg8::EpiUq E{(const float*)(ws + WS_SSQ), (const float*)(ws + WS_COS), (const float*)(ws + WS_SIN), (bf16_t*)(ws + WS_Q)};
                    pg8::gemm_phase<pg8::EpiUq, pg8::StaticOrder>(F.lds + RING_OFF, g, S, E); }
                PH_END();
                if (EN(10) && PH_ON()) {
                    for (int it = F.vcu; it < 256; it += F.G) { const int tri = it >> 4, bin = it & 15;
                        for (int e = 0; e < 8; ++e) { const unsigned code = att::MLA_BINS[bin][e]; if (code == 0xFFu) break;
                            const int bh = tri * 3 + (int)(code >> 4), qb = (int)(code & 15), b = bh / NH, h = bh % NH; const size_t tok0 = (size_t)b * SEQ;
                            att::attn_unit<192, true>(F.lds + RING_OFF, (const bf16_t*)(ws + WS_Q) + (tok0 + qb * 256) * (NH * DQKH) + h * DQKH, NH * DQKH,
                                (const bf16_t*)(ws + WS_KN) + tok0 * TOKW + h * DNOPE, TOKW, (const bf16_t*)(ws + WS_KR) + tok0 * DROPE, DROPE,
                                (const bf16_t*)(ws + WS_VV) + tok0 * TOKW + h * DVH, TOKW, CAT + (tok0 + qb * 256) * DM + h * DVH, DM, qb * 256, 4 * (qb + 1), 0.07216878364870322f * 1.4426950408889634f); } }
                }
            }
            if (EN(11) && PH_ON()) {
                for (int it = F.vcu; it < BATCH * 4 * (SEQ / 256); it += F.G) { const int b = it >> 6, h = (it >> 4) & 3, qb = it & 15; const size_t tok0 = (size_t)b * SEQ + qb * 256;
                    att::attn_unit<128, false>(F.lds + RING_OFF, QMEM + tok0 * MEMW + h * 128, MEMW, MK + (size_t)b * NMEM * 1024 + h * 128, 1024, nullptr, 0,
                        MK + (size_t)b * NMEM * 1024 + MEMW + h * 128, 1024, CAT + tok0 * DM + TOKW + h * 128, DM, 0, NMEM / 64, 0.08838834764831845f * 1.4426950408889634f); }
            }
            PH_END();
            if (EN(12) && PH_ON()) { pg8::Gemm g{CAT, (const bf16_t*)(ws + WS_WOUT) + (size_t)l * DM * DM, DM, DM, DM}; pg8::StaticOrder S; S.init(M / 256, DM / 256, F.G, bx); pg8::EpiBf16 E{FB, DM};
                pg8::gemm_phase<pg8::EpiBf16, pg8::StaticOrder>(F.lds + RING_OFF, g, S, E); }
            PH_END();
            if (EN(4) && PH_ON()) thin_phase(F, FB, X, X, gl + 3 * DM, 1.0f, gl + 4 * DM, HB, nullptr, nullptr);
            PH_END();
        } else if (l == NA - 1) {
            if (EN(13) && PH_ON()) { pg8::Gemm g{(const bf16_t*)(ws + WS_HKV), (const bf16_t*)(ws + WS_DKV), DM, DM, DM}; pg8::StaticOrder S; S.init(M / 256, 3, F.G, bx);
                pg8::EpiDkv E{(bf16_t*)(ws + WS_CKV), (float*)(ws + WS_SSQ) + (size_t)M * 8, (const float*)(ws + WS_COS), (const float*)(ws + WS_SIN), (bf16_t*)(ws + WS_KR)};
                pg8::gemm_phase<pg8::EpiDkv, pg8::StaticOrder>(F.lds + RING_OFF, g, S, E); }
            PH_END();
            if (EN(13) && PH_ON()) { pg8::Gemm g{(const bf16_t*)(ws + WS_CKV), (const bf16_t*)(ws + WS_UKV), KVRANK, KVRANK, KVRANK}; pg8::StaticOrder S; S.init(M / 256, 3072 / 256, F.G, bx);
                pg8::EpiUkv E{(const float*)(ws + WS_SSQ) + (size_t)M * 8, (bf16_t*)(ws + WS_KN), (bf16_t*)(ws + WS_VV)};
                pg8::gemm_phase<pg8::EpiUkv, pg8::StaticOrder>(F.lds + RING_OFF, g, S, E); }
            PH_END();
        }
    }
#undef PH_ON
#undef PH_END
#undef ws
#undef bx
#undef X
#undef HB
#undef FB
#undef ACT
#undef CAT
#undef QMEM
#undef gl
#undef MK
}
constexpr int N_PHASES = 2 + 8 * 3 + 2 * 7 + 2 * 5 + 2;

extern "C" void kernel_launch(void* const* d_in, const int* in_sizes, int n_in, void* d_out, int out_size, void* d_ws, size_t ws_size, hipStream_t stream) {
    static int grid = 0;
    if (grid == 0) {
        if (n_in != 30 || in_sizes[0] != M * DM || out_size != M * DM || ws_size < WS_END) { fprintf(stderr, "kernel_launch: shape / workspace mismatch (n_in %d, in0 %d, out %d, ws %zu, need %zu)\n", n_in, n_in > 0 ? in_sizes[0] : -1, out_size, ws_size, (size_t)WS_END); grid = -1; return; }
        int dev = 0, cus = 0, per_cu = 0;
        if (hipGetDevice(&dev) != hipSuccess || hipDeviceGetAttribute(&cus, hipDeviceAttributeMultiprocessorCount, dev) != hipSuccess) { grid = -1; return; }
        if (hipFuncSetAttribute((const void*)trunk_fwd, hipFuncAttributeMaxDynamicSharedMemorySize, LDS_BYTES) != hipSuccess) { fprintf(stderr, "kernel_launch: hipFuncSetAttribute failed\n"); grid = -1; return; }
        if (hipOccupancyMaxActiveBlocksPerMultiprocessor(&per_cu, (const void*)trunk_fwd, NWAVES * 64, LDS_BYTES) != hipSuccess || per_cu < 1) { fprintf(stderr, "kernel_launch: occupancy query reports %d\n", per_cu); }
        (void)hipGetLastError();
        grid = cus;
    }
    if (grid < 0) return;
    if (hipMemsetAsync((char*)d_ws + WS_CTL, 0, CTL_ZERO_BYTES, stream) != hipSuccess) return;
    Args a{};
    for (int i = 0; i < 30; ++i) a.in[i] = (const float*)d_in[i];
    a.out = (float*)d_out; a.wsp = (unsigned char*)d_ws;
#if MK_PER_PHASE
    for (int p = 0; p < N_PHASES; ++p) { a.ph_lo = p; a.ph_hi = p + 1; hipLaunchKernelGGL(trunk_fwd, dim3(grid), dim3(NWAVES * 64), LDS_BYTES, stream, a); }
#else
    a.ph_lo = 0; a.ph_hi = N_PHASES;
    hipLaunchKernelGGL(trunk_fwd, dim3(grid), dim3(NWAVES * 64), LDS_BYTES, stream, a);
#endif
    const hipError_t le = hipPeekAtLastError();
    if (le != hipSuccess) fprintf(stderr, "kernel_launch: launch failed: %s\n", hipGetErrorName(le));
}
```

Measured before the change: 10.73 ms.

## Keep residual stream in bf16 workspace, simplify rope sincos, add phase-replay scaffolding

```diff
diff --git a/kernel.hip b/kernel.hip
--- a/kernel.hip
+++ b/kernel.hip
@@ -10,6 +10,13 @@
 #define EN_MASK 0xFFFF
 #endif
 #define EN(b) ((EN_MASK >> (b)) & 1)
+#ifndef REP_MASK
+#define REP_MASK 0
+#endif
+#define REPG(b) ((REP_MASK >> (b)) & 1)
+#ifndef NPASS
+#define NPASS 1
+#endif
 constexpr int DM = 2048, BATCH = 4, SEQ = 4096, M = BATCH * SEQ, DEPTH = 4, NA = 2;
 constexpr int NMEM = 256, MEMW = 512, TOKW = 1536, DFF = 5632;
 constexpr int S5G = 96, S5P = 64, S5C = 16, S5T = 16, NCHUNK = M / S5T, CPB = SEQ / S5T;
@@ -165,7 +172,7 @@
                     float y[8]; unpack8(yw, y); f32x4 v0, v1;
 #pragma unroll
                     for (int j = 0; j < 4; ++j) { v0[j] = y[j] * fast_sigmoid(acc[ai][bj][m][0][j] + b0[j]); v1[j] = y[4 + j] * fast_sigmoid(acc[ai][bj][m][1][j] + b1[j]); }
-                    *(u32x4*)(CAT + (size_t)row * DM + c0) = pack8(v0, v1); } }
+                    *(u32x4*)(CAT + (size_t)row * DM + c0) = pack8(v0, v1); asm volatile("" ::: "memory"); } }
     }
 };
 __device__ __forceinline__ void ssq_partial(const f32x4 (&acc)[2][2][4][2], int ai, int m, float* SSQ, int row, int pn, int wc, int fq) {
@@ -213,7 +220,8 @@
                 for (int bj = 0; bj < 2; ++bj) { const int c0 = u.pn * BM + bj * HALF + wc * 32 + 8 * fq; const int h = c0 / DQKH, j = c0 - h * DQKH;
                     const f32x4 a0 = acc[ai][bj][m][0] * rs, a1 = acc[ai][bj][m][1] * rs;
                     if (j < DNOPE) *(u32x4*)(Q + (size_t)row * (NH * DQKH) + c0) = pack8(a0, a1);
-                    else rope_store(a0, a1, cs, sn, row, ((j - DNOPE) >> 3) * 4, Q + (size_t)row * (NH * DQKH) + h * DQKH + DNOPE); } }
+                    else rope_store(a0, a1, cs, sn, row, ((j - DNOPE) >> 3) * 4, Q + (size_t)row * (NH * DQKH) + h * DQKH + DNOPE); }
+                asm volatile("" ::: "memory"); }
     }
 };
 struct EpiDkv {
@@ -228,7 +236,8 @@
                 if (u.pn < 2) { ssq_partial(acc, ai, m, SSQ, row, u.pn, wc, fq);
 #pragma unroll
                     for (int bj = 0; bj < 2; ++bj) *(u32x4*)(CKV + (size_t)row * KVRANK + u.pn * BM + bj * HALF + wc * 32 + 8 * fq) = pack8(acc[ai][bj][m][0], acc[ai][bj][m][1]); }
-                else if (wc < 2) rope_store(acc[ai][0][m][0], acc[ai][0][m][1], cs, sn, row, (wc * 4 + fq) * 4, KR + (size_t)row * DROPE); }
+                else if (wc < 2) rope_store(acc[ai][0][m][0], acc[ai][0][m][1], cs, sn, row, (wc * 4 + fq) * 4, KR + (size_t)row * DROPE);
+                asm volatile("" ::: "memory"); }
     }
 };
 struct EpiUkv {
@@ -241,7 +250,8 @@
 #pragma unroll
             for (int m = 0; m < 4; ++m) { const int row = row0 + ai * HALF + m * 16; const float rs = rstd_from_ssq(SSQ, row);
 #pragma unroll
-                for (int bj = 0; bj < 2; ++bj) *(u32x4*)(base + (size_t)row * TOKW + colt + bj * HALF) = pack8(acc[ai][bj][m][0] * rs, acc[ai][bj][m][1] * rs); }
+                for (int bj = 0; bj < 2; ++bj) *(u32x4*)(base + (size_t)row * TOKW + colt + bj * HALF) = pack8(acc[ai][bj][m][0] * rs, acc[ai][bj][m][1] * rs);
+                asm volatile("" ::: "memory"); }
     }
 };
 
@@ -293,6 +303,7 @@
     for (;;) {
         const bool has_next = S.next(ui + 1, nxt);
         const char* nA = has_next ? (const char*)g.A + (size_t)nxt.pm * tstepA : cA; const char* nB = has_next ? (const char*)g.Bt + (size_t)nxt.pn * tstepB : cB;
+#pragma unroll 1
         for (int t = 0; t < nt; t += 2) {
             const bool last = (t == nt - 2);
             const char* a1 = cA + (size_t)(t + 1) * kstepA;
@@ -495,7 +506,8 @@
 constexpr size_t WS_SSQ = WS_CKV + (size_t)M * KVRANK * 2;
 constexpr size_t WS_KR = WS_SSQ + (size_t)2 * M * 8 * 4;
 constexpr size_t WS_KN = WS_KR + (size_t)M * DROPE * 2, WS_VV = WS_KN + (size_t)M * TOKW * 2;
-constexpr size_t WS_ACT = WS_VV + (size_t)M * TOKW * 2;
+constexpr size_t WS_XB = WS_VV + (size_t)M * TOKW * 2;
+constexpr size_t WS_ACT = WS_XB + (size_t)M * DM * 2;
 constexpr size_t WS_UH = WS_ACT;
 constexpr size_t WS_SEND = WS_UH + (size_t)S5G * NCHUNK * 384 * 2;
 constexpr size_t WS_Y = WS_SEND + (size_t)S5G * NCHUNK * 128 * 4;
@@ -588,15 +600,16 @@
     return v;
 }
 __device__ __forceinline__ void sincos_d(double a, float& s, float& c) {
-    const double n = __builtin_rint(a * 0.63661977236758134308); const double r = __builtin_fma(-n, 1.57079632679489661923, a) - n * 6.123233995736766e-17;
-    const double r2 = r * r;
-    const double sp = r * (1.0 + r2 * (-1.0 / 6 + r2 * (1.0 / 120 + r2 * (-1.0 / 5040 + r2 * (1.0 / 362880 + r2 * (-1.0 / 39916800 + r2 * (1.0 / 6227020800.0)))))));
-    const double cp = 1.0 + r2 * (-0.5 + r2 * (1.0 / 24 + r2 * (-1.0 / 720 + r2 * (1.0 / 40320 + r2 * (-1.0 / 3628800 + r2 * (1.0 / 479001600.0 + r2 * (-1.0 / 87178291200.0)))))));
+    const double n = __builtin_rint(a * 0.63661977236758134308); const float r = (float)(__builtin_fma(-n, 1.57079632679489661923, a) - n * 6.123233995736766e-17);
+    const float r2 = r * r;
+    const float sp = r * (1.0f + r2 * (-1.6666667e-1f + r2 * (8.3333333e-3f + r2 * (-1.9841270e-4f + r2 * (2.7557319e-6f + r2 * (-2.5052108e-8f))))));
+    const float cp = 1.0f + r2 * (-0.5f + r2 * (4.1666667e-2f + r2 * (-1.3888889e-3f + r2 * (2.4801587e-5f + r2 * (-2.7557319e-7f + r2 * 2.0876757e-9f)))));
     const int q = (int)((long long)n & 3);
-    const double ss = (q & 1) ? cp : sp, cc = (q & 1) ? sp : cp;
-    s = (float)((q & 2) ? -ss : ss); c = (float)(((q + 1) & 2) ? -cc : cc);
-}
-
+    const float ss = (q & 1) ? cp : sp, cc = (q & 1) ? sp : cp;
+    s = (q & 2) ? -ss : ss; c = ((q + 1) & 2) ? -cc : cc;
+}
+
+__constant__ double ROPE_INV_FREQ[32] = {1.0, 0.7498942093324559, 0.5623413251903491, 0.4216965034285822, 0.31622776601683794, 0.23713737056616552, 0.1778279410038923, 0.1333521432163324, 0.1, 0.07498942093324558, 0.05623413251903491, 0.042169650342858224, 0.03162277660168379, 0.023713737056616554, 0.01778279410038923, 0.01333521432163324, 0.01, 0.007498942093324558, 0.005623413251903491, 0.004216965034285823, 0.0031622776601683794, 0.0023713737056616554, 0.0017782794100389228, 0.001333521432163324, 0.001, 0.0007498942093324559, 0.0005623413251903491, 0.00042169650342858224, 0.00031622776601683794, 0.00023713737056616554, 0.00017782794100389227, 0.0001333521432163324};
 enum { MAP_PLAIN = 0, MAP_GATE = 1, MAP_UP = 2, MAP_ROPE64 = 3, MAP_UQ = 4 };
 __device__ __forceinline__ int rope_pos(int d) { const int half = d >> 5, i = d & 31; return 8 * (i >> 2) + 4 * half + (i & 3); }
 __device__ __forceinline__ int map_row(int mode, int n) {
@@ -621,10 +634,13 @@
         *(GAS u32x4*)(WT + (size_t)(row_off + map_row(mode, n0 + n)) * ldo + k0 + 8 * c) = o; }
     LDS_WAIT(); asm volatile("" ::: "memory");
 }
-__device__ __forceinline__ void rms_row_to_bf16(const float* xrow, const float* gain, bf16_t* orow, int lane) {
+__device__ __forceinline__ void rms_row_to_bf16(const float* xrow, const float* gain, bf16_t* orow, int lane, bf16_t* xbrow = nullptr) {
     f32x4 v[8]; float s = 0.f;
 #pragma unroll
     for (int j = 0; j < 4; ++j) { v[2 * j] = *(const f32x4*)(xrow + j * 512 + lane * 8); v[2 * j + 1] = *(const f32x4*)(xrow + j * 512 + lane * 8 + 4); }
+    if (xbrow) {
+#pragma unroll
+        for (int j = 0; j < 4; ++j) *(u32x4*)(xbrow + j * 512 + lane * 8) = pack8(v[2 * j], v[2 * j + 1]); }
 #pragma unroll
     for (int j = 0; j < 8; ++j) s += (v[j][0] * v[j][0] + v[j][1] * v[j][1]) + (v[j][2] * v[j][2] + v[j][3] * v[j][3]);
     const float rstd = 1.0f / sqrtf(wave_sum(s) * (1.0f / DM) + EPS);
@@ -711,20 +727,22 @@
         if (r < I_UK) { transpose_item(a.in[27], KVRANK, TOKW, (bf16_t*)(ws + WS_UKV), KVRANK, 0, MAP_PLAIN, a.in[26], scr, r, F.lane); continue; } r -= I_UK;
         transpose_item(a.in[28], KVRANK, TOKW, (bf16_t*)(ws + WS_UKV), KVRANK, TOKW, MAP_PLAIN, a.in[26], scr, r, F.lane);
     }
-    for (int m = gw; m < M; m += NGW) rms_row_to_bf16(a.in[0] + (size_t)m * DM, a.in[3], (bf16_t*)(ws + WS_HB) + (size_t)m * DM, F.lane);
+    for (int m = gw; m < M; m += NGW) rms_row_to_bf16(a.in[0] + (size_t)m * DM, a.in[3], (bf16_t*)(ws + WS_HB) + (size_t)m * DM, F.lane, (bf16_t*)(ws + WS_XB) + (size_t)m * DM);
     for (int m = gw; m < 4 * 1024; m += NGW) { const int l = m >> 10, r = m & 1023; rms_row_to_bf16(a.in[1] + (size_t)r * DM, a.in[8] + l * DM, (bf16_t*)(ws + WS_MEMN) + (size_t)m * DM, F.lane); }
     const int* pos = (const int*)a.in[2];
     for (int e = (F.vcu * 512 + F.tid); e < M * 32; e += F.G * 512) { const int tok = e >> 5, i = e & 31;
-        const double inv = exp2(-(double)(2 * i) * (13.287712379549449 / 64.0));
+        const double inv = ROPE_INV_FREQ[i];
         float s, c; sincos_d((double)pos[tok] * inv, s, c); ((float*)(ws + WS_COS))[e] = c; ((float*)(ws + WS_SIN))[e] = s; }
 }
-__device__ __forceinline__ void thin_phase(Frame& F, const bf16_t* fsrc, const float* xsrc, float* xdst, const float* gpost, float scale, const float* gnext, bf16_t* hb, const float* gkv, bf16_t* hkv) {
+__device__ __forceinline__ void thin_phase(Frame& F, const bf16_t* fsrc, const bf16_t* xbsrc, bf16_t* xbdst, float* xout, const float* gpost, float scale, const float* gnext, bf16_t* hb, const float* gkv, bf16_t* hkv) {
     const int gw = F.vcu * NWAVES + F.wave, NGW = F.G * NWAVES, lane = F.lane;
     for (int m = gw; m < M; m += NGW) {
-        const bf16_t* fr = fsrc + (size_t)m * DM; const float* xr = xsrc + (size_t)m * DM; float* xo = xdst + (size_t)m * DM;
-        float f[32]; f32x4 x[8];
-#pragma unroll
-        for (int j = 0; j < 4; ++j) { unpack8(*(const u32x4*)(fr + j * 512 + lane * 8), f + 8 * j); x[2 * j] = *(const f32x4*)(xr + j * 512 + lane * 8); x[2 * j + 1] = *(const f32x4*)(xr + j * 512 + lane * 8 + 4); }
+        const bf16_t* fr = fsrc + (size_t)m * DM; const bf16_t* xr = xbsrc + (size_t)m * DM;
+        float f[32]; float xv[32]; f32x4 x[8];
+#pragma unroll
+        for (int j = 0; j < 4; ++j) { unpack8(*(const u32x4*)(fr + j * 512 + lane * 8), f + 8 * j); unpack8(*(const u32x4*)(xr + j * 512 + lane * 8), xv + 8 * j); }
+#pragma unroll
+        for (int j = 0; j < 8; ++j) x[j] = (f32x4){xv[4 * j], xv[4 * j + 1], xv[4 * j + 2], xv[4 * j + 3]};
         float s = 0.f;
 #pragma unroll
         for (int j = 0; j < 32; ++j) s += f[j] * f[j];
@@ -734,18 +752,21 @@
         for (int j = 0; j < 4; ++j) { const f32x4 g0 = *(const f32x4*)(gpost + j * 512 + lane * 8), g1 = *(const f32x4*)(gpost + j * 512 + lane * 8 + 4);
 #pragma unroll
             for (int e = 0; e < 4; ++e) { x[2 * j][e] += f[8 * j + e] * rf * g0[e]; x[2 * j + 1][e] += f[8 * j + 4 + e] * rf * g1[e]; }
-            *(f32x4*)(xo + j * 512 + lane * 8) = x[2 * j]; *(f32x4*)(xo + j * 512 + lane * 8 + 4) = x[2 * j + 1];
+            if (xout) { *(f32x4*)(xout + (size_t)m * DM + j * 512 + lane * 8) = x[2 * j]; *(f32x4*)(xout + (size_t)m * DM + j * 512 + lane * 8 + 4) = x[2 * j + 1]; }
+            else *(u32x4*)(xbdst + (size_t)m * DM + j * 512 + lane * 8) = pack8(x[2 * j], x[2 * j + 1]);
             s2 += (x[2 * j][0] * x[2 * j][0] + x[2 * j][1] * x[2 * j][1]) + (x[2 * j][2] * x[2 * j][2] + x[2 * j][3] * x[2 * j][3]);
             s2 += (x[2 * j + 1][0] * x[2 * j + 1][0] + x[2 * j + 1][1] * x[2 * j + 1][1]) + (x[2 * j + 1][2] * x[2 * j + 1][2] + x[2 * j + 1][3] * x[2 * j + 1][3]); }
-        const float rx = 1.0f / sqrtf(wave_sum(s2) * (1.0f / DM) + EPS);
-        if (gnext) {
-#pragma unroll
-            for (int j = 0; j < 4; ++j) { const f32x4 g0 = *(const f32x4*)(gnext + j * 512 + lane * 8), g1 = *(const f32x4*)(gnext + j * 512 + lane * 8 + 4);
-                *(u32x4*)(hb + (size_t)m * DM + j * 512 + lane * 8) = pack8(x[2 * j] * rx * g0, x[2 * j + 1] * rx * g1); } }
-        if (gkv) {
-#pragma unroll
-            for (int j = 0; j < 4; ++j) { const f32x4 g0 = *(const f32x4*)(gkv + j * 512 + lane * 8), g1 = *(const f32x4*)(gkv + j * 512 + lane * 8 + 4);
-                *(u32x4*)(hkv + (size_t)m * DM + j * 512 + lane * 8) = pack8(x[2 * j] * rx * g0, x[2 * j + 1] * rx * g1); } }
+        if (gnext || gkv) {
+            const float rx = 1.0f / sqrtf(wave_sum(s2) * (1.0f / DM) + EPS);
+            if (gnext) {
+#pragma unroll
+                for (int j = 0; j < 4; ++j) { const f32x4 g0 = *(const f32x4*)(gnext + j * 512 + lane * 8), g1 = *(const f32x4*)(gnext + j * 512 + lane * 8 + 4);
+                    *(u32x4*)(hb + (size_t)m * DM + j * 512 + lane * 8) = pack8(x[2 * j] * rx * g0, x[2 * j + 1] * rx * g1); } }
+            if (gkv) {
+#pragma unroll
+                for (int j = 0; j < 4; ++j) { const f32x4 g0 = *(const f32x4*)(gkv + j * 512 + lane * 8), g1 = *(const f32x4*)(gkv + j * 512 + lane * 8 + 4);
+                    *(u32x4*)(hkv + (size_t)m * DM + j * 512 + lane * 8) = pack8(x[2 * j] * rx * g0, x[2 * j + 1] * rx * g1); } }
+        }
     }
 }
 __device__ __forceinline__ void s5_scan_phase(Frame& F, unsigned char* ws, int la) {
@@ -778,63 +799,69 @@
     const int lo = args.ph_lo, hi = args.ph_hi; int pid = 0;
 #define PH_ON() (pid >= lo && pid < hi)
 #define PH_FRESH() do { int t_ = threadIdx.x; asm volatile("" : "+v"(t_)); F.tid = t_; F.lane = t_ & 63; F.wave = __builtin_amdgcn_readfirstlane(t_ >> 6); wsg = (GAS unsigned char*)args.wsp; asm volatile("" : "+s"(wsg)); } while (0)
-#define PH_END() do { if (!MK_PER_PHASE && pid >= lo && pid + 1 < hi) { XcdBarrier bar_; bar_.bar = (unsigned*)(ws + WS_CTL) + 1024; bar_.x = xb_xcc_id(); bar_.st = (volatile LAS unsigned*)(F.lds + MISC_OFF) + 8; xcd_barrier(bar_); } ++pid; PH_FRESH(); } while (0)
+#define PH_BAR() do { if (!MK_PER_PHASE && pid >= lo && pid + 1 < hi) { XcdBarrier bar_; bar_.bar = (unsigned*)(ws + WS_CTL) + 1024; bar_.x = xb_xcc_id(); bar_.st = (volatile LAS unsigned*)(F.lds + MISC_OFF) + 8; xcd_barrier(bar_); } PH_FRESH(); } while (0)
+#define PH_LOOP(k) for (int rep_ = 0; rep_ <= REPG(k); ++rep_, ({ PH_BAR(); }))
+#define PH_LOOP_NB(k) for (int rep_ = 0; rep_ <= REPG(k); ++rep_)
+#define PH_END() do { ++pid; } while (0)
 #define bx ((int)blockIdx.x)
 #define X (args.out)
 #define HB ((bf16_t*)(ws + WS_HB))
+#define XB ((bf16_t*)(ws + WS_XB))
 #define FB ((bf16_t*)(ws + WS_FB))
 #define ACT ((bf16_t*)(ws + WS_ACT))
 #define CAT ((bf16_t*)(ws + WS_CAT))
 #define QMEM ((bf16_t*)(ws + WS_QMEM))
 
-    if (EN(0) && PH_ON()) p0_prologue(args, F);
+    for (int pass_ = 0; pass_ < NPASS; ++pass_) { PH_FRESH();
+    PH_LOOP(0) if (EN(0) && PH_ON()) p0_prologue(args, F);
     PH_END();
-    if (EN(1) && PH_ON()) { pg8::Gemm g{(const bf16_t*)(ws + WS_MEMN), (const bf16_t*)(ws + WS_MEMW), DM, DM, DM}; pg8::MemKvOrder S{F.G, bx}; pg8::EpiMemKv E{(bf16_t*)(ws + WS_MKV)};
+    PH_LOOP(1) if (EN(1) && PH_ON()) { pg8::Gemm g{(const bf16_t*)(ws + WS_MEMN), (const bf16_t*)(ws + WS_MEMW), DM, DM, DM}; pg8::MemKvOrder S{F.G, bx}; pg8::EpiMemKv E{(bf16_t*)(ws + WS_MKV)};
         pg8::gemm_phase<pg8::EpiMemKv, pg8::MemKvOrder>(F.lds + RING_OFF, g, S, E); }
     PH_END();
 
     for (int hl = 0; hl < 2 * DEPTH; ++hl) {
         const int l = hl >> 1, s = hl & 1, ff = l * 2 + s;
 #define gl (args.in[3] + (size_t)l * 6 * DM)
-        if (EN(2) && PH_ON()) { pg8::Gemm g{HB, (const bf16_t*)(ws + WS_GU + ff * SZ_GU), DM, DM, DM}; pg8::StaticOrder S; S.init(M / 256, 2 * DFF / 256, F.G, bx); pg8::EpiSwiGLU E{ACT};
+        PH_LOOP(2) if (EN(2) && PH_ON()) { pg8::Gemm g{HB, (const bf16_t*)(ws + WS_GU + ff * SZ_GU), DM, DM, DM}; pg8::StaticOrder S; S.init(M / 256, 2 * DFF / 256, F.G, bx); pg8::EpiSwiGLU E{ACT};
             pg8::gemm_phase<pg8::EpiSwiGLU, pg8::StaticOrder>(F.lds + RING_OFF, g, S, E); }
         PH_END();
-        if (EN(3) && PH_ON()) { pg8::Gemm g{ACT, (const bf16_t*)(ws + WS_DN + ff * SZ_DN), DFF, DFF, DFF}; pg8::StaticOrder S; S.init(M / 256, DM / 256, F.G, bx); pg8::EpiBf16 E{FB, DM};
+        PH_LOOP(3) if (EN(3) && PH_ON()) { pg8::Gemm g{ACT, (const bf16_t*)(ws + WS_DN + ff * SZ_DN), DFF, DFF, DFF}; pg8::StaticOrder S; S.init(M / 256, DM / 256, F.G, bx); pg8::EpiBf16 E{FB, DM};
             pg8::gemm_phase<pg8::EpiBf16, pg8::StaticOrder>(F.lds + RING_OFF, g, S, E); }
         PH_END();
-        if (EN(4) && PH_ON()) { const float* xsrc = (hl == 0) ? args.in[0] : X;
+        PH_LOOP(4) if (EN(4) && PH_ON()) {
             const float* gnext = s == 0 ? gl + 2 * DM : (l + 1 < DEPTH ? args.in[3] + (size_t)(l + 1) * 6 * DM : nullptr);
             const float* gkv = (s == 1 && l == NA - 1) ? args.in[24] : nullptr;
-            thin_phase(F, FB, xsrc, X, gl + (s == 0 ? 1 : 5) * DM, 0.5f, gnext, HB, gkv, (bf16_t*)(ws + WS_HKV)); }
+            const bool fin = (hl == 2 * DEPTH - 1);
+            thin_phase(F, FB, XB, rep_ ? (bf16_t*)(ws + WS_ACT) : XB, fin ? X : nullptr, gl + (s == 0 ? 1 : 5) * DM, 0.5f, gnext, rep_ ? CAT : HB, rep_ ? nullptr : gkv, (bf16_t*)(ws + WS_HKV)); }
         PH_END();
         if (s == 0) {
 #define MK ((const bf16_t*)(ws + WS_MKV) + (size_t)l * 1024 * 1024)
             if (l < NA) {
-                if (EN(5) && PH_ON()) { pg8::Gemm g{HB, (const bf16_t*)(ws + WS_AIN) + (size_t)l * DM * DM, DM, DM, DM}; pg8::StaticOrder S; S.init(M / 256, DM / 256, F.G, bx); pg8::EpiAin E{(bf16_t*)(ws + WS_UH), QMEM};
+                PH_LOOP(5) if (EN(5) && PH_ON()) { pg8::Gemm g{HB, (const bf16_t*)(ws + WS_AIN) + (size_t)l * DM * DM, DM, DM, DM}; pg8::StaticOrder S; S.init(M / 256, DM / 256, F.G, bx); pg8::EpiAin E{(bf16_t*)(ws + WS_UH), QMEM};
                     pg8::gemm_phase<pg8::EpiAin, pg8::StaticOrder>(F.lds + RING_OFF, g, S, E); }
                 PH_END();
-                if (EN(6) && PH_ON()) { pg8::Gemm g{(const bf16_t*)(ws + WS_UH), (const bf16_t*)(ws + WS_GM) + (size_t)l * S5G * 256 * 256, 256, 384, 256}; pg8::S5Order S{F.G, bx}; pg8::EpiS5State E{(float*)(ws + WS_SEND)};
+                PH_LOOP(6) if (EN(6) && PH_ON()) { pg8::Gemm g{(const bf16_t*)(ws + WS_UH), (const bf16_t*)(ws + WS_GM) + (size_t)l * S5G * 256 * 256, 256, 384, 256}; pg8::S5Order S{F.G, bx}; pg8::EpiS5State E{(float*)(ws + WS_SEND)};
                     pg8::gemm_phase<pg8::EpiS5State, pg8::S5Order>(F.lds + RING_OFF, g, S, E); }
                 PH_END();
-                if (EN(7) && PH_ON()) s5_scan_phase(F, ws, l);
+                PH_LOOP(7) if (EN(7) && PH_ON()) s5_scan_phase(F, ws, l);
                 PH_END();
-                if (EN(6) && PH_ON()) { pg8::Gemm g{(const bf16_t*)(ws + WS_UH), (const bf16_t*)(ws + WS_TF) + (size_t)l * S5G * 256 * 384, 384, 384, 384}; pg8::S5Order S{F.G, bx}; pg8::EpiS5Out E{(bf16_t*)(ws + WS_Y)};
+                PH_LOOP(6) if (EN(6) && PH_ON()) { pg8::Gemm g{(const bf16_t*)(ws + WS_UH), (const bf16_t*)(ws + WS_TF) + (size_t)l * S5G * 256 * 384, 384, 384, 384}; pg8::S5Order S{F.G, bx}; pg8::EpiS5Out E{(bf16_t*)(ws + WS_Y)};
                     pg8::gemm_phase<pg8::EpiS5Out, pg8::S5Order>(F.lds + RING_OFF, g, S, E); }
                 PH_END();
-                if (EN(8) && PH_ON()) { pg8::Gemm g{(const bf16_t*)(ws + WS_Y), (const bf16_t*)(ws + WS_GLU) + (size_t)l * TOKW * TOKW, TOKW, 0, TOKW}; pg8::StaticOrder S; S.init(M / 256, TOKW / 256, F.G, bx);
+                PH_LOOP_NB(8) if (EN(8) && PH_ON()) { pg8::Gemm g{(const bf16_t*)(ws + WS_Y), (const bf16_t*)(ws + WS_GLU) + (size_t)l * TOKW * TOKW, TOKW, 0, TOKW}; pg8::StaticOrder S; S.init(M / 256, TOKW / 256, F.G, bx);
                     pg8::EpiGlu E{(const bf16_t*)(ws + WS_Y), args.in[20] + (size_t)l * TOKW, CAT};
                     pg8::gemm_phase<pg8::EpiGlu, pg8::StaticOrder, 1>(F.lds + RING_OFF, g, S, E); }
             } else {
                 const int j = l - NA;
-                if (EN(9) && PH_ON()) { pg8::Gemm g{HB, (const bf16_t*)(ws + WS_BIN) + (size_t)j * 1024 * DM, DM, DM, DM}; pg8::StaticOrder S; S.init(M / 256, 1024 / 256, F.G, bx);
+                PH_LOOP(9) if (EN(9) && PH_ON()) { pg8::Gemm g{HB, (const bf16_t*)(ws + WS_BIN) + (size_t)j * 1024 * DM, DM, DM, DM}; pg8::StaticOrder S; S.init(M / 256, 1024 / 256, F.G, bx);
                     pg8::EpiBin E{(bf16_t*)(ws + WS_CQ), (float*)(ws + WS_SSQ), QMEM};
                     pg8::gemm_phase<pg8::EpiBin, pg8::StaticOrder>(F.lds + RING_OFF, g, S, E); }
                 PH_END();
-                if (EN(9) && PH_ON()) { pg8::Gemm g{(const bf16_t*)(ws + WS_CQ), (const bf16_t*)(ws + WS_UQ) + (size_t)j * NH * DQKH * QRANK, QRANK, QRANK, QRANK}; pg8::StaticOrder S; S.init(M / 256, NH * DQKH / 256, F.G, bx);
+                PH_LOOP(9) if (EN(9) && PH_ON()) { pg8::Gemm g{(const bf16_t*)(ws + WS_CQ), (const bf16_t*)(ws + WS_UQ) + (size_t)j * NH * DQKH * QRANK, QRANK, QRANK, QRANK}; pg8::StaticOrder S; S.init(M / 256, NH * DQKH / 256, F.G, bx);
                     pg8::EpiUq E{(const float*)(ws + WS_SSQ), (const float*)(ws + WS_COS), (const float*)(ws + WS_SIN), (bf16_t*)(ws + WS_Q)};
                     pg8::gemm_phase<pg8::EpiUq, pg8::StaticOrder>(F.lds + RING_OFF, g, S, E); }
                 PH_END();
-                if (EN(10) && PH_ON()) {
+                PH_LOOP_NB(10) if (EN(10) && PH_ON()) {
                     for (int it = F.vcu; it < 256; it += F.G) { const int tri = it >> 4, bin = it & 15;
                         for (int e = 0; e < 8; ++e) { const unsigned code = att::MLA_BINS[bin][e]; if (code == 0xFFu) break;
                             const int bh = tri * 3 + (int)(code >> 4), qb = (int)(code & 15), b = bh / NH, h = bh % NH; const size_t tok0 = (size_t)b * SEQ;
@@ -843,34 +870,39 @@
                                 (const bf16_t*)(ws + WS_VV) + tok0 * TOKW + h * DVH, TOKW, CAT + (tok0 + qb * 256) * DM + h * DVH, DM, qb * 256, 4 * (qb + 1), 0.07216878364870322f * 1.4426950408889634f); } }
                 }
             }
-            if (EN(11) && PH_ON()) {
+            PH_LOOP(11) if (EN(11) && PH_ON()) {
                 for (int it = F.vcu; it < BATCH * 4 * (SEQ / 256); it += F.G) { const int b = it >> 6, h = (it >> 4) & 3, qb = it & 15; const size_t tok0 = (size_t)b * SEQ + qb * 256;
                     att::attn_unit<128, false>(F.lds + RING_OFF, QMEM + tok0 * MEMW + h * 128, MEMW, MK + (size_t)b * NMEM * 1024 + h * 128, 1024, nullptr, 0,
                         MK + (size_t)b * NMEM * 1024 + MEMW + h * 128, 1024, CAT + tok0 * DM + TOKW + h * 128, DM, 0, NMEM / 64, 0.08838834764831845f * 1.4426950408889634f); }
             }
             PH_END();
-            if (EN(12) && PH_ON()) { pg8::Gemm g{CAT, (const bf16_t*)(ws + WS_WOUT) + (size_t)l * DM * DM, DM, DM, DM}; pg8::StaticOrder S; S.init(M / 256, DM / 256, F.G, bx); pg8::EpiBf16 E{FB, DM};
+            PH_LOOP(12) if (EN(12) && PH_ON()) { pg8::Gemm g{CAT, (const bf16_t*)(ws + WS_WOUT) + (size_t)l * DM * DM, DM, DM, DM}; pg8::StaticOrder S; S.init(M / 256, DM / 256, F.G, bx); pg8::EpiBf16 E{FB, DM};
                 pg8::gemm_phase<pg8::EpiBf16, pg8::StaticOrder>(F.lds + RING_OFF, g, S, E); }
             PH_END();
-            if (EN(4) && PH_ON()) thin_phase(F, FB, X, X, gl + 3 * DM, 1.0f, gl + 4 * DM, HB, nullptr, nullptr);
+            PH_LOOP(4) if (EN(4) && PH_ON()) thin_phase(F, FB, XB, rep_ ? (bf16_t*)(ws + WS_ACT) : XB, nullptr, gl + 3 * DM, 1.0f, gl + 4 * DM, rep_ ? CAT : HB, nullptr, nullptr);
             PH_END();
         } else if (l == NA - 1) {
-            if (EN(13) && PH_ON()) { pg8::Gemm g{(const bf16_t*)(ws + WS_HKV), (const bf16_t*)(ws + WS_DKV), DM, DM, DM}; pg8::StaticOrder S; S.init(M / 256, 3, F.G, bx);
+            PH_LOOP(13) if (EN(13) && PH_ON()) { pg8::Gemm g{(const bf16_t*)(ws + WS_HKV), (const bf16_t*)(ws + WS_DKV), DM, DM, DM}; pg8::StaticOrder S; S.init(M / 256, 3, F.G, bx);
                 pg8::EpiDkv E{(bf16_t*)(ws + WS_CKV), (float*)(ws + WS_SSQ) + (size_t)M * 8, (const float*)(ws + WS_COS), (const float*)(ws + WS_SIN), (bf16_t*)(ws + WS_KR)};
                 pg8::gemm_phase<pg8::EpiDkv, pg8::StaticOrder>(F.lds + RING_OFF, g, S, E); }
             PH_END();
-            if (EN(13) && PH_ON()) { pg8::Gemm g{(const bf16_t*)(ws + WS_CKV), (const bf16_t*)(ws + WS_UKV), KVRANK, KVRANK, KVRANK}; pg8::StaticOrder S; S.init(M / 256, 3072 / 256, F.G, bx);
+            PH_LOOP(13) if (EN(13) && PH_ON()) { pg8::Gemm g{(const bf16_t*)(ws + WS_CKV), (const bf16_t*)(ws + WS_UKV), KVRANK, KVRANK, KVRANK}; pg8::StaticOrder S; S.init(M / 256, 3072 / 256, F.G, bx);
                 pg8::EpiUkv E{(const float*)(ws + WS_SSQ) + (size_t)M * 8, (bf16_t*)(ws + WS_KN), (bf16_t*)(ws + WS_VV)};
                 pg8::gemm_phase<pg8::EpiUkv, pg8::StaticOrder>(F.lds + RING_OFF, g, S, E); }
             PH_END();
         }
     }
+    }
 #undef PH_ON
 #undef PH_END
+#undef PH_BAR
+#undef PH_LOOP
+#undef PH_LOOP_NB
 #undef ws
 #undef bx
 #undef X
 #undef HB
+#undef XB
 #undef FB
 #undef ACT
 #undef CAT
@@ -899,7 +931,7 @@
 #if MK_PER_PHASE
     for (int p = 0; p < N_PHASES; ++p) { a.ph_lo = p; a.ph_hi = p + 1; hipLaunchKernelGGL(trunk_fwd, dim3(grid), dim3(NWAVES * 64), LDS_BYTES, stream, a); }
 #else
-    a.ph_lo = 0; a.ph_hi = N_PHASES;
+    a.ph_lo = 0; a.ph_hi = N_PHASES * NPASS;
     hipLaunchKernelGGL(trunk_fwd, dim3(grid), dim3(NWAVES * 64), LDS_BYTES, stream, a);
 #endif
     const hipError_t le = hipPeekAtLastError();
```

Result: faster. 10.51 ms (-2.1%).
